# Optimization experiments

Hardware: AMD Instinct MI355X
Metric: run time of the kernel (lower is better)

## Reference

```python
"""Two layers of a hybrid parallel-head-group diffusion backbone over latent grid tokens with a context prefix.

Inputs: x (BATCH, SEQ, D_MODEL) noisy latent tokens on a GRID_W-wide grid; c (BATCH, D_MODEL) conditioning vector;
ctx (BATCH, CTX_LEN, D_MODEL) context tokens; c_ctx (D_MODEL,) learned context modulation vector; per-layer weights stacked on a leading DEPTH axis.
Output: (BATCH, SEQ, D_MODEL) latent stream after DEPTH layers.
Each layer: adaLN-modulated sandwich-RMSNorm sub-layers. The mixer sub-layer uses one combined input projection whose columns are partitioned
into three parallel head groups (GQA softmax attention with QK-RMSNorm and 2-D axial rotary, bidirectional chunkwise retention, bidirectional
Mamba-2 SSD); group outputs are concatenated into one output projection. The channel sub-layer is a squared-ReLU MLP.
"""
import jax
import jax.numpy as jnp
from jax import lax
import numpy as np

D_MODEL = 1024
BATCH = 8
SEQ = 2048
DEPTH = 2

GRID_W = 64
CTX_LEN = 256
HEAD_DIM = 64
H_ATT = 6
H_KV = 2
H_RET = 4
H_SSD = 6
SSD_GROUPS = 2
SSD_STATE = 128
SSD_CONV = 5
D_ATT = H_ATT * HEAD_DIM
D_KV = H_KV * HEAD_DIM
D_RET = H_RET * HEAD_DIM
D_SSD = H_SSD * HEAD_DIM
D_XBC = D_SSD + 2 * SSD_GROUPS * SSD_STATE
D_MIX = D_ATT + D_RET + D_SSD
D_FF = 4 * D_MODEL
IN_SPLITS = (D_ATT, D_KV, D_KV, D_RET, D_RET, D_RET, D_RET, D_SSD, D_XBC, 2 * H_SSD)
D_IN = sum(IN_SPLITS)
Q_BLOCK = 128
CHUNK = 128
ROPE_THETA = 10000.0
EPS = 1e-6
F32 = jnp.float32


def rmsnorm(x, g):
    xf = x.astype(F32)
    y = xf * lax.rsqrt(jnp.mean(xf * xf, axis=-1, keepdims=True) + EPS)
    return (y * g.astype(F32)).astype(x.dtype)


def grid_rope(n):
    rows = n // GRID_W
    row = jnp.broadcast_to(jnp.arange(rows)[:, None], (rows, GRID_W)).reshape(n)
    col = jnp.broadcast_to(jnp.arange(GRID_W)[None, :], (rows, GRID_W)).reshape(n)
    half = HEAD_DIM // 2
    inv_freq = ROPE_THETA ** (-jnp.arange(0, half, 2, dtype=F32) / half)
    ang = jnp.stack([row, col], axis=-1).astype(F32)[:, :, None] * inv_freq
    ang = jnp.concatenate([ang, ang], axis=-1)
    return jnp.cos(ang), jnp.sin(ang)


def apply_rope(x, cos, sin):
    b, n, h, d = x.shape
    xr = x.astype(F32).reshape(b, n, h, 2, d // 2)
    x1, x2 = jnp.split(xr, 2, axis=-1)
    rot = jnp.concatenate([-x2, x1], axis=-1)
    out = xr * cos[:, None] + rot * sin[:, None]
    return out.reshape(b, n, h, d).astype(x.dtype)


def depthwise_conv(x, w, b):
    y = lax.conv_general_dilated(x, w[:, None, :].astype(x.dtype), window_strides=(1,),
                                 padding=[(SSD_CONV // 2, SSD_CONV // 2)],
                                 dimension_numbers=('NWC', 'WIO', 'NWC'),
                                 feature_group_count=x.shape[-1])
    return y + b.astype(x.dtype)


def chunked_recurrence(q, k, v, log_a, s0, strict):
    b, h, l, n = q.shape
    p = v.shape[-1]
    nc = l // CHUNK
    qc = q.astype(F32).reshape(b, h, nc, CHUNK, n)
    kc = k.astype(F32).reshape(b, h, nc, CHUNK, n)
    vc = v.astype(F32).reshape(b, h, nc, CHUNK, p)
    cum = jnp.cumsum(log_a.astype(F32).reshape(b, h, nc, CHUNK), axis=-1)
    idx = jnp.arange(CHUNK)
    mask = (idx[:, None] > idx[None, :]) if strict else (idx[:, None] >= idx[None, :])
    decay = jnp.exp(jnp.where(mask, cum[..., :, None] - cum[..., None, :], -jnp.inf))
    scores = jnp.einsum('bhcin,bhcjn->bhcij', qc, kc) * decay
    y_intra = jnp.einsum('bhcij,bhcjp->bhcip', scores, vc)
    last = cum[..., -1:]
    d_state = jnp.einsum('bhcj,bhcjn,bhcjp->bhcnp', jnp.exp(last - cum), kc, vc)
    chunk_decay = jnp.exp(last[..., 0])

    def step(s, inp):
        dec, ds = inp
        return dec[..., None, None] * s + ds, s

    s_final, s_in = lax.scan(step, s0.astype(F32),
                             (jnp.moveaxis(chunk_decay, 2, 0), jnp.moveaxis(d_state, 2, 0)))
    s_in = jnp.moveaxis(s_in, 0, 2)
    y_inter = jnp.exp(cum)[..., None] * jnp.einsum('bhcin,bhcnp->bhcip', qc, s_in)
    return (y_intra + y_inter).reshape(b, h, l, p), s_final


def final_state(k, v, log_a):
    cum = jnp.cumsum(log_a.astype(F32), axis=-1)
    w = jnp.exp(cum[..., -1:] - cum)
    return jnp.einsum('bhl,bhln,bhlp->bhnp', w, k.astype(F32), v.astype(F32))


def bidirectional_recurrence(q, ks, v, las, qc, kcs, vc, lacs, need_ctx_out):
    bsz, h, _, n_state = q.shape
    p = v.shape[-1]
    y_dirs = []
    yc_dirs = []
    for direction in range(2):
        rev = direction == 1
        fl = (lambda t: jnp.flip(t, axis=2)) if rev else (lambda t: t)
        if need_ctx_out:
            yc_d, s_ctx = chunked_recurrence(fl(qc), fl(kcs[direction]), fl(vc), fl(lacs[direction]),
                                             jnp.zeros((bsz, h, n_state, p), F32), rev)
            yc_dirs.append(fl(yc_d))
        else:
            s_ctx = final_state(fl(kcs[direction]), fl(vc), fl(lacs[direction]))
        y_d, _ = chunked_recurrence(fl(q), fl(ks[direction]), fl(v), fl(las[direction]), s_ctx, rev)
        y_dirs.append(fl(y_d))
    y = (y_dirs[0] + y_dirs[1]).astype(v.dtype)
    if not need_ctx_out:
        return y, None
    return y, (yc_dirs[0] + yc_dirs[1]).astype(vc.dtype)


def sdpa(qh, keys, vals):
    b, lq = qh.shape[:2]
    qg = qh.reshape(b, lq, H_KV, H_ATT // H_KV, HEAD_DIM)
    s = jnp.einsum('bqkgd,bskd->bkgqs', qg, keys).astype(F32) * (HEAD_DIM ** -0.5)
    pr = jax.nn.softmax(s, axis=-1).astype(vals.dtype)
    o = jnp.einsum('bkgqs,bskd->bqkgd', pr, vals)
    return o.reshape(b, lq, D_ATT)


def attention_mixer(q, k, v, qc, kc, vc, qn_g, kn_g, cos, sin, need_ctx_out):
    b, n, _ = q.shape
    lc = kc.shape[1]
    q = apply_rope(rmsnorm(q.reshape(b, n, H_ATT, HEAD_DIM), qn_g), cos, sin)
    k = apply_rope(rmsnorm(k.reshape(b, n, H_KV, HEAD_DIM), kn_g), cos, sin)
    kc = rmsnorm(kc.reshape(b, lc, H_KV, HEAD_DIM), kn_g)
    vc = vc.reshape(b, lc, H_KV, HEAD_DIM)
    keys = jnp.concatenate([k, kc], axis=1)
    vals = jnp.concatenate([v.reshape(b, n, H_KV, HEAD_DIM), vc], axis=1)
    nb = n // Q_BLOCK
    q_blocks = jnp.moveaxis(q.reshape(b, nb, Q_BLOCK, H_ATT, HEAD_DIM), 1, 0)
    out = lax.map(lambda qb: sdpa(qb, keys, vals), q_blocks)
    out = jnp.moveaxis(out, 0, 1).reshape(b, n, D_ATT)
    if not need_ctx_out:
        return out, None
    out_c = sdpa(rmsnorm(qc.reshape(b, lc, H_ATT, HEAD_DIM), qn_g), kc, vc)
    return out, out_c


def head_groupnorm(y, gain, bias):
    mu = jnp.mean(y, axis=-1, keepdims=True)
    var = jnp.mean(jnp.square(y - mu), axis=-1, keepdims=True)
    yn = (y - mu) * lax.rsqrt(var + EPS)
    b, h, l, p = y.shape
    yn = jnp.transpose(yn, (0, 2, 1, 3)).reshape(b, l, h * p)
    return yn * gain.astype(F32) + bias.astype(F32)


def retention_mixer(q, k, v, g, qc, kc, vc, gc, decay_logit, gn_g, gn_b, cos, sin, need_ctx_out):
    b, n, _ = q.shape
    lc = qc.shape[1]
    heads = lambda t: t.reshape(t.shape[0], t.shape[1], H_RET, HEAD_DIM)
    bhld = lambda t: jnp.transpose(t, (0, 2, 1, 3))
    kscale = HEAD_DIM ** -0.5
    q = bhld(apply_rope(heads(q), cos, sin))
    k = bhld(apply_rope(heads(k), cos, sin)) * kscale
    v = bhld(heads(v))
    qc = bhld(heads(qc))
    kc = bhld(heads(kc)) * kscale
    vc = bhld(heads(vc))
    log_gamma = jax.nn.log_sigmoid(decay_logit.astype(F32))
    las = tuple(jnp.broadcast_to(log_gamma[d][None, :, None], (b, H_RET, n)) for d in range(2))
    lacs = tuple(jnp.broadcast_to(log_gamma[d][None, :, None], (b, H_RET, lc)) for d in range(2))
    y, yc = bidirectional_recurrence(q, (k, k), v, las, qc, (kc, kc), vc, lacs, need_ctx_out)
    out = (head_groupnorm(y.astype(F32), gn_g, gn_b) * jax.nn.silu(g.astype(F32))).astype(g.dtype)
    if not need_ctx_out:
        return out, None
    out_c = (head_groupnorm(yc.astype(F32), gn_g, gn_b) * jax.nn.silu(gc.astype(F32))).astype(gc.dtype)
    return out, out_c


def ssd_prep(xbc, dt_raw, conv_w, conv_b, dt_bias, a_log):
    b, l, _ = xbc.shape
    xbc = jax.nn.silu(depthwise_conv(xbc, conv_w, conv_b))
    xs, bm, cm = jnp.split(xbc, [D_SSD, D_SSD + SSD_GROUPS * SSD_STATE], axis=-1)
    rep = H_SSD // SSD_GROUPS
    xs = jnp.transpose(xs.reshape(b, l, H_SSD, HEAD_DIM), (0, 2, 1, 3))
    bm = jnp.repeat(jnp.transpose(bm.reshape(b, l, SSD_GROUPS, SSD_STATE), (0, 2, 1, 3)), rep, axis=1)
    cm = jnp.repeat(jnp.transpose(cm.reshape(b, l, SSD_GROUPS, SSD_STATE), (0, 2, 1, 3)), rep, axis=1)
    dt = jax.nn.softplus(dt_raw.astype(F32).reshape(b, l, 2, H_SSD) + dt_bias.astype(F32))
    dt = jnp.transpose(dt, (2, 0, 3, 1))
    a = -jnp.exp(a_log.astype(F32))
    las = tuple(dt[d] * a[d][None, :, None] for d in range(2))
    ks = tuple(bm.astype(F32) * dt[d][..., None] for d in range(2))
    return xs, cm, ks, las


def ssd_finish(y, xs, z, d_skip, norm_g):
    y = y + d_skip.astype(y.dtype)[None, :, None, None] * xs
    b, _, l, _ = y.shape
    y = jnp.transpose(y, (0, 2, 1, 3)).reshape(b, l, D_SSD)
    return rmsnorm(y * jax.nn.silu(z), norm_g)


def ssd_mixer(z, xbc, dt_raw, zc, xbcc, dtc_raw, conv_w, conv_b, dt_bias, a_log, d_skip, norm_g, need_ctx_out):
    xs, cm, ks, las = ssd_prep(xbc, dt_raw, conv_w, conv_b, dt_bias, a_log)
    xsc, cmc, ksc, lasc = ssd_prep(xbcc, dtc_raw, conv_w, conv_b, dt_bias, a_log)
    y, yc = bidirectional_recurrence(cm, ks, xs, las, cmc, ksc, xsc, lasc, need_ctx_out)
    out = ssd_finish(y, xs, z, d_skip, norm_g)
    if not need_ctx_out:
        return out, None
    return out, ssd_finish(yc, xsc, zc, d_skip, norm_g)


def squared_relu_mlp(h, w1, w2):
    return jnp.square(jax.nn.relu(h @ w1)) @ w2


def trunk_layer(x, xc, mod, mod_c, norm_g, w_in, w_out, qn_g, kn_g, ret_decay, ret_gn_g, ret_gn_b,
                conv_w, conv_b, dt_bias, a_log, d_skip, ssd_norm_g, w_ff1, w_ff2, cos, sin, need_ctx_out):
    sh1, sc1, g1, sh2, sc2, g2 = jnp.split(mod, 6, axis=-1)
    csh1, csc1, cg1, csh2, csc2, cg2 = jnp.split(mod_c, 6, axis=-1)
    split_idx = np.cumsum(IN_SPLITS)[:-1].tolist()
    h = rmsnorm(x, norm_g[0]) * (1 + sc1[:, None]) + sh1[:, None]
    hc = rmsnorm(xc, norm_g[0]) * (1 + csc1) + csh1
    qa, ka, va, qr, kr, vr, gr, z, xbc, dt = jnp.split(h @ w_in, split_idx, axis=-1)
    qac, kac, vac, qrc, krc, vrc, grc, zc, xbcc, dtc = jnp.split(hc @ w_in, split_idx, axis=-1)
    att, att_c = attention_mixer(qa, ka, va, qac, kac, vac, qn_g, kn_g, cos, sin, need_ctx_out)
    ret, ret_c = retention_mixer(qr, kr, vr, gr, qrc, krc, vrc, grc, ret_decay, ret_gn_g, ret_gn_b,
                                 cos, sin, need_ctx_out)
    ssd, ssd_c = ssd_mixer(z, xbc, dt, zc, xbcc, dtc, conv_w, conv_b, dt_bias, a_log, d_skip, ssd_norm_g,
                           need_ctx_out)
    o = jnp.concatenate([att, ret, ssd], axis=-1) @ w_out
    x = x + g1[:, None] * rmsnorm(o, norm_g[1])
    h2 = rmsnorm(x, norm_g[2]) * (1 + sc2[:, None]) + sh2[:, None]
    x = x + g2[:, None] * rmsnorm(squared_relu_mlp(h2, w_ff1, w_ff2), norm_g[3])
    if need_ctx_out:
        oc = jnp.concatenate([att_c, ret_c, ssd_c], axis=-1) @ w_out
        xc = xc + cg1 * rmsnorm(oc, norm_g[1])
        h2c = rmsnorm(xc, norm_g[2]) * (1 + csc2) + csh2
        xc = xc + cg2 * rmsnorm(squared_relu_mlp(h2c, w_ff1, w_ff2), norm_g[3])
    return x, xc


def setup_inputs(seed: int = 0) -> dict:
    key = jax.random.key(seed)
    ks = jax.random.split(key, 24)
    nrm = lambda k, shape, s: jax.random.normal(k, shape, F32) * s
    gamma = 1.0 - 2.0 ** (-5.0 - jnp.arange(H_RET, dtype=F32))
    ret_logit = jnp.log(gamma) - jnp.log1p(-gamma)
    dt0 = jnp.exp(jax.random.uniform(ks[15], (DEPTH, 2, H_SSD), F32, jnp.log(1e-3), jnp.log(1e-1)))
    return {
        'x': nrm(ks[0], (BATCH, SEQ, D_MODEL), 1.0),
        'c': nrm(ks[1], (BATCH, D_MODEL), 1.0),
        'ctx': nrm(ks[2], (BATCH, CTX_LEN, D_MODEL), 1.0),
        'c_ctx': nrm(ks[3], (D_MODEL,), 1.0),
        'w_mod': nrm(ks[4], (DEPTH, D_MODEL, 6 * D_MODEL), 0.5 * D_MODEL ** -0.5),
        'b_mod': nrm(ks[5], (DEPTH, 6 * D_MODEL), 0.01),
        'norm_g': 1.0 + nrm(ks[6], (DEPTH, 4, D_MODEL), 0.05),
        'w_in': nrm(ks[7], (DEPTH, D_MODEL, D_IN), D_MODEL ** -0.5),
        'w_out': nrm(ks[8], (DEPTH, D_MIX, D_MODEL), D_MIX ** -0.5),
        'q_norm_g': 1.0 + nrm(ks[9], (DEPTH, HEAD_DIM), 0.05),
        'k_norm_g': 1.0 + nrm(ks[10], (DEPTH, HEAD_DIM), 0.05),
        'ret_decay_logit': ret_logit + nrm(ks[11], (DEPTH, 2, H_RET), 0.05),
        'ret_gn_g': 1.0 + nrm(ks[12], (DEPTH, D_RET), 0.05),
        'ret_gn_b': nrm(ks[13], (DEPTH, D_RET), 0.01),
        'ssd_conv_w': nrm(ks[14], (DEPTH, SSD_CONV, D_XBC), SSD_CONV ** -0.5),
        'ssd_conv_b': nrm(ks[16], (DEPTH, D_XBC), 0.01),
        'ssd_dt_bias': dt0 + jnp.log(-jnp.expm1(-dt0)),
        'ssd_a_log': jnp.log(jax.random.uniform(ks[17], (DEPTH, 2, H_SSD), F32, 1.0, 16.0)),
        'ssd_d': 1.0 + nrm(ks[18], (DEPTH, H_SSD), 0.1),
        'ssd_norm_g': 1.0 + nrm(ks[19], (DEPTH, D_SSD), 0.05),
        'w_ff1': nrm(ks[20], (DEPTH, D_MODEL, D_FF), D_MODEL ** -0.5),
        'w_ff2': nrm(ks[21], (DEPTH, D_FF, D_MODEL), D_FF ** -0.5),
    }


def reference(x, c, ctx, c_ctx, w_mod, b_mod, norm_g, w_in, w_out, q_norm_g, k_norm_g, ret_decay_logit,
              ret_gn_g, ret_gn_b, ssd_conv_w, ssd_conv_b, ssd_dt_bias, ssd_a_log, ssd_d, ssd_norm_g,
              w_ff1, w_ff2):
    n = x.shape[1]
    cos, sin = grid_rope(n)
    sc = jax.nn.silu(c)
    scc = jax.nn.silu(c_ctx)
    xc = ctx
    for layer in range(DEPTH):
        mod = sc @ w_mod[layer] + b_mod[layer]
        mod_c = scc @ w_mod[layer] + b_mod[layer]
        x, xc = trunk_layer(x, xc, mod, mod_c, norm_g[layer], w_in[layer], w_out[layer],
                            q_norm_g[layer], k_norm_g[layer], ret_decay_logit[layer],
                            ret_gn_g[layer], ret_gn_b[layer], ssd_conv_w[layer], ssd_conv_b[layer],
                            ssd_dt_bias[layer], ssd_a_log[layer], ssd_d[layer], ssd_norm_g[layer],
                            w_ff1[layer], w_ff2[layer], cos, sin, layer < DEPTH - 1)
    return x
```

## Files before the change

kernel.hip:

```cpp
#include <hip/hip_runtime.h>
#include <hip/hip_bf16.h>
#include <cstdio>
#include <cstdint>
#ifndef MK_PER_PHASE
#define MK_PER_PHASE 0
#endif
namespace pg8 {
#define PG8_LAS __attribute__((address_space(3)))
typedef unsigned short bf16_t;
typedef short bf16x8 __attribute__((ext_vector_type(8)));
typedef float f32x4 __attribute__((ext_vector_type(4)));
typedef unsigned u32x4 __attribute__((ext_vector_type(4)));
constexpr int BM = 256, BK = 64, HALF = 128, HTB = HALF * BK * 2  , STAGE_BYTES = 8 * HTB, NXCD = 8, WGM = 4;

__host__ __device__ __forceinline__ int lds_byte(int r, int c) { const int st = (r >> 4) * 2 + (c >> 5), rr = r & 15, cc = c & 31, ob = rr * 64 + cc * 2; return st * 1024 + (ob ^ (((ob >> 9) & 1) << 5)); }
__host__ __device__ __forceinline__ void stage_rc(int b, int& R, int& C) { const int st = b / 1024, sb = b % 1024, swz = sb ^ (((sb >> 9) & 1) << 5); R = (st >> 1) * 16 + swz / 64; C = (st & 1) * 32 + (swz % 64) / 2; }
__host__ __device__ __forceinline__ int perm32(int rho) { const int n = rho >> 4, i = rho & 15; return 8 * (i >> 2) + 4 * n + (i & 3); }

struct Unit { int pm, pn, ko, ks, nkt; };
struct Gemm { const bf16_t* A; const bf16_t* Bt; int M, N, K, ld; };

struct StaticOrder {
    int nM, nN, nwg, G, c, nkt;
    __host__ __device__ void init(int M, int N, int G_, int c_, int nkt_) { nM = M / BM; nN = N / BM; nwg = nM * nN; G = G_; c = c_; nkt = nkt_; }
    __host__ __device__ bool next(int i, Unit& u) const {
        const long L = (long)i * G + c; if (L >= nwg) return false;
        int wgid = (int)L; { const int q = nwg / NXCD, r = nwg % NXCD, xcd = wgid % NXCD, off = wgid / NXCD; wgid = (xcd < r ? xcd * (q + 1) : r * (q + 1) + (xcd - r) * q) + off; }
        const int nig = WGM * nN, gid = wgid / nig, fm = gid * WGM, gsz = (nM - fm) < WGM ? (nM - fm) : WGM;
        u.pm = fm + ((wgid % nig) % gsz); u.pn = (wgid % nig) / gsz; u.ko = 0; u.ks = -1; u.nkt = nkt; return true;
    }
    __device__ __forceinline__ void a_ready(const Unit&) const {}
    __device__ __forceinline__ void done(const Unit&) const {}
};

struct SplitKOrder {
    int pm0, npm, nN, nks, kslice, G, c;
    __host__ __device__ void init(int pm0_, int npm_, int nN_, int nks_, int kslice_, int G_, int c_) { pm0 = pm0_; npm = npm_; nN = nN_; nks = nks_; kslice = kslice_; G = G_; c = c_; }
    __host__ __device__ bool next(int i, Unit& u) const {
        const long L = (long)i * G + c; if (L >= (long)npm * nN * nks) return false;
        const int l = (int)L, ks = l / (npm * nN), t = l % (npm * nN);
        u.pn = t / npm; u.pm = pm0 + t % npm; u.ks = ks; u.ko = ks * kslice; u.nkt = kslice / BK; return true;
    }
    __device__ __forceinline__ void a_ready(const Unit&) const {}
    __device__ __forceinline__ void done(const Unit&) const {}
};
struct ComboOrder {
    StaticOrder s; SplitKOrder k; int rs;
    __host__ __device__ void init(const StaticOrder& s_, const SplitKOrder& k_) { s = s_; k = k_; rs = (s.nwg + s.G - 1) / s.G; }
    __host__ __device__ bool next(int i, Unit& u) const { if (i < rs) return s.next(i, u); return k.next(i - rs, u); }
    __device__ __forceinline__ void a_ready(const Unit&) const {}
    __device__ __forceinline__ void done(const Unit&) const {}
};
__device__ __forceinline__ unsigned cvt_pk_bf16(float lo, float hi) { unsigned r; asm volatile("v_cvt_pk_bf16_f32 %0, %1, %2" : "=v"(r) : "v"(lo), "v"(hi)); return r; }
__device__ __forceinline__ void st16_wt(void* p, u32x4 v) { asm volatile("global_store_dwordx4 %0, %1, off sc1\n\ts_nop 1" :: "v"(p), "v"(v) : "memory"); }
template <int ACT> struct EpiStore {
    static constexpr bool PERM = true, AFTER_DRAIN = false;
    bf16_t* O; int ldc; bf16_t* Os; size_t slab; int row_sub;
    __device__ __forceinline__ void operator()(const f32x4 (&acc)[2][2][4][2], const Unit& u, int wr, int wc, int fr, int fq) const {
        const int row0 = u.pm * BM + wr * 64 + fr - (u.ks < 0 ? 0 : row_sub); const int col0 = u.pn * BM + wc * 32 + 8 * fq; bf16_t* Ob = u.ks < 0 ? O : Os + (size_t)u.ks * slab;
#pragma unroll
        for (int ai = 0; ai < 2; ++ai)
#pragma unroll
            for (int m = 0; m < 4; ++m) { bf16_t* rowp = Ob + (size_t)(row0 + ai * HALF + m * 16) * ldc + col0;
#pragma unroll
                for (int bj = 0; bj < 2; ++bj) { f32x4 v0 = acc[ai][bj][m][0], v1 = acc[ai][bj][m][1];
                    if (ACT == 2) {
#pragma unroll
                        for (int e = 0; e < 4; ++e) { float a = v0[e] > 0.f ? v0[e] : 0.f; v0[e] = a * a; float b = v1[e] > 0.f ? v1[e] : 0.f; v1[e] = b * b; } }
                    u32x4 w; w.x = cvt_pk_bf16(v0[0], v0[1]); w.y = cvt_pk_bf16(v0[2], v0[3]); w.z = cvt_pk_bf16(v1[0], v1[1]); w.w = cvt_pk_bf16(v1[2], v1[3]);
                    st16_wt(rowp + bj * HALF, w); } }
    }
};
template <class Epi, class Sched, bool ALIGN_EPI = false, bool SP2 = false>
__device__ __forceinline__ void gemm_phase(PG8_LAS unsigned char* lds, const Gemm g, const Sched& S, const Epi& E) {
    const int tid = threadIdx.x, wid = __builtin_amdgcn_readfirstlane(tid >> 6), lane = tid & 63, wr = wid >> 2, wc = wid & 3, fr = lane & 15, fq = lane >> 4;
    const int K = g.ld;
    unsigned voffA[2], voffB[2];
#pragma unroll
    for (int i = 0; i < 2; ++i) { int R, C; stage_rc(tid * 16 + i * 8192, R, C); const int Rb = Epi::PERM ? ((R & ~31) + perm32(R & 31)) : R;
        voffA[i] = (unsigned)(R * K + C) * 2u; voffB[i] = (unsigned)(Rb * K + C) * 2u; }
    const size_t kstep = (size_t)(BK * 2);
    const size_t hstep = (size_t)HALF * K * 2;
    const size_t tstep = 2 * hstep;
    const unsigned ldsw = (unsigned)wid * 1024u;
    const int aoff = lds_byte(wr * 64 + fr, fq * 8), boff = lds_byte(wc * 32 + fr, fq * 8);
#define PG8_SA(b, h) (((b) * 2 + (h)) * HTB)
#define PG8_SB(b, h) ((4 + (b) * 2 + (h)) * HTB)
#define PG8_STAGE(bufoff, gbase, voff) do { _Pragma("unroll") for (int _i = 0; _i < 2; ++_i) \
        __builtin_amdgcn_global_load_lds((const unsigned*)((const char*)(gbase) + (voff)[_i]), (PG8_LAS unsigned*)(lds + (bufoff) + ldsw + _i * 8192), 16, 0, 0); } while (0)
#define PG8_LDA(dst, b, h) do { _Pragma("unroll") for (int m = 0; m < 4; ++m) _Pragma("unroll") for (int k = 0; k < 2; ++k) dst[m][k] = *(const PG8_LAS bf16x8*)(lds + PG8_SA(b, h) + aoff + m * 2048 + k * 1024); } while (0)
#define PG8_LDB(dst, b, h) do { _Pragma("unroll") for (int n = 0; n < 2; ++n) _Pragma("unroll") for (int k = 0; k < 2; ++k) dst[n][k] = *(const PG8_LAS bf16x8*)(lds + PG8_SB(b, h) + boff + n * 2048 + k * 1024); } while (0)
#define PG8_MMA(ai, bj, At, Bt) do { __builtin_amdgcn_s_setprio(1); _Pragma("unroll") for (int m = 0; m < 4; ++m) _Pragma("unroll") for (int n = 0; n < 2; ++n) _Pragma("unroll") for (int k = 0; k < 2; ++k) \
        acc[ai][bj][m][n] = __builtin_amdgcn_mfma_f32_16x16x32_bf16(Bt[n][k], At[m][k], acc[ai][bj][m][n], 0, 0, 0); __builtin_amdgcn_s_setprio(0); } while (0)
#define PG8_WAIT_V(n) asm volatile("s_waitcnt vmcnt(" #n ")" ::: "memory")
#define PG8_WAIT_L(n) asm volatile("s_waitcnt lgkmcnt(" #n ")" ::: "memory")
#define PG8_BAR __builtin_amdgcn_s_barrier()
#define PG8_SCHED __builtin_amdgcn_sched_barrier(0)
    Unit cur, nxt; int ui = 0;
    if (!S.next(0, cur)) return;
    f32x4 acc[2][2][4][2];
#pragma unroll
    for (int a = 0; a < 2; ++a)
#pragma unroll
        for (int b = 0; b < 2; ++b)
#pragma unroll
            for (int m = 0; m < 4; ++m)
#pragma unroll
                for (int n = 0; n < 2; ++n) acc[a][b][m][n] = (f32x4){0.f, 0.f, 0.f, 0.f};
    bf16x8 At[4][2], B0[2][2], B1[2][2];
    const char* cA = (const char*)g.A + (size_t)cur.pm * tstep + (size_t)cur.ko * 2; const char* cB = (const char*)g.Bt + (size_t)cur.pn * tstep + (size_t)cur.ko * 2;
    S.a_ready(cur);
    if constexpr (SP2) {
        PG8_STAGE(PG8_SB(0, 0), cB, voffB); PG8_STAGE(PG8_SB(0, 1), cB + hstep, voffB); PG8_STAGE(PG8_SA(0, 0), cA, voffA); PG8_STAGE(PG8_SA(0, 1), cA + hstep, voffA);
        if (wr == 1) PG8_BAR;
        PG8_WAIT_V(2); PG8_BAR;
        PG8_STAGE(PG8_SB(1, 0), cB + kstep, voffB); PG8_STAGE(PG8_SA(1, 0), cA + kstep, voffA); PG8_STAGE(PG8_SB(1, 1), cB + hstep + kstep, voffB);
        PG8_WAIT_V(6); PG8_BAR;
    } else {
        PG8_STAGE(PG8_SB(0, 0), cB, voffB); PG8_STAGE(PG8_SA(0, 0), cA, voffA); PG8_STAGE(PG8_SB(0, 1), cB + hstep, voffB); PG8_STAGE(PG8_SA(0, 1), cA + hstep, voffA);
        if (wr == 1) PG8_BAR;
        PG8_WAIT_V(4); PG8_BAR;
        PG8_STAGE(PG8_SB(1, 0), cB + kstep, voffB); PG8_STAGE(PG8_SA(1, 0), cA + kstep, voffA); PG8_STAGE(PG8_SB(1, 1), cB + hstep + kstep, voffB);
        PG8_WAIT_V(6); PG8_BAR;
    }
    for (;;) {
        const bool has_next = S.next(ui + 1, nxt); const int nt = cur.nkt;
        const char* nA = has_next ? (const char*)g.A + (size_t)nxt.pm * tstep + (size_t)nxt.ko * 2 : cA; const char* nB = has_next ? (const char*)g.Bt + (size_t)nxt.pn * tstep + (size_t)nxt.ko * 2 : cB;
        for (int t = 0; t < nt; t += 2) {
            const bool last = (t == nt - 2);
            const char* a1 = cA + (size_t)(t + 1) * kstep;
            const char* a2 = last ? nA : cA + (size_t)(t + 2) * kstep; const char* b2 = last ? nB : cB + (size_t)(t + 2) * kstep;
            const char* a3 = a2 + kstep; const char* b3 = b2 + kstep;
            if (last && has_next) S.a_ready(nxt);
            if constexpr (SP2) {
            PG8_LDB(B0, 0, 0); PG8_LDB(B1, 0, 1); PG8_SCHED; PG8_LDA(At, 0, 0); PG8_STAGE(PG8_SA(1, 1), a1 + hstep, voffA);
            PG8_WAIT_V(8); PG8_WAIT_L(0); PG8_BAR; PG8_MMA(0, 0, At, B0); PG8_MMA(0, 1, At, B1); PG8_BAR; PG8_SCHED;
            PG8_LDA(At, 0, 1); PG8_STAGE(PG8_SB(0, 0), b2, voffB); PG8_STAGE(PG8_SB(0, 1), b2 + hstep, voffB); PG8_STAGE(PG8_SA(0, 0), a2, voffA);
            PG8_WAIT_V(8); PG8_WAIT_L(0); PG8_BAR; PG8_MMA(1, 0, At, B0); PG8_MMA(1, 1, At, B1); PG8_BAR; PG8_SCHED;
            PG8_LDB(B0, 1, 0); PG8_LDB(B1, 1, 1); PG8_SCHED; PG8_LDA(At, 1, 0); PG8_STAGE(PG8_SA(0, 1), a2 + hstep, voffA);
            PG8_WAIT_V(8); PG8_WAIT_L(0); PG8_BAR; PG8_MMA(0, 0, At, B0); PG8_MMA(0, 1, At, B1); PG8_BAR; PG8_SCHED;
            PG8_LDA(At, 1, 1); PG8_STAGE(PG8_SB(1, 0), b3, voffB); PG8_STAGE(PG8_SB(1, 1), b3 + hstep, voffB); PG8_STAGE(PG8_SA(1, 0), a3, voffA);
            PG8_WAIT_V(8); PG8_WAIT_L(0); PG8_BAR; PG8_MMA(1, 0, At, B0); PG8_MMA(1, 1, At, B1); PG8_BAR; PG8_SCHED;
            } else {
            PG8_LDB(B0, 0, 0); PG8_SCHED; PG8_LDA(At, 0, 0); PG8_STAGE(PG8_SA(1, 1), a1 + hstep, voffA);
            PG8_WAIT_L(8); PG8_BAR; PG8_WAIT_L(0); PG8_MMA(0, 0, At, B0); PG8_BAR; PG8_SCHED;
            PG8_LDB(B1, 0, 1); PG8_STAGE(PG8_SB(0, 0), b2, voffB);
            PG8_BAR; PG8_WAIT_L(0); PG8_MMA(0, 1, At, B1); PG8_BAR;
            PG8_LDA(At, 0, 1); PG8_STAGE(PG8_SA(0, 0), a2, voffA);
            PG8_BAR; PG8_WAIT_L(0); PG8_MMA(1, 0, At, B0); PG8_BAR; PG8_SCHED;
            PG8_STAGE(PG8_SB(0, 1), b2 + hstep, voffB);
            PG8_WAIT_V(6); PG8_BAR; PG8_MMA(1, 1, At, B1); PG8_BAR;
            PG8_LDB(B0, 1, 0); PG8_SCHED; PG8_LDA(At, 1, 0); PG8_STAGE(PG8_SA(0, 1), a2 + hstep, voffA);
            PG8_WAIT_L(8); PG8_BAR; PG8_WAIT_L(0); PG8_MMA(0, 0, At, B0); PG8_BAR; PG8_SCHED;
            PG8_LDB(B1, 1, 1); PG8_STAGE(PG8_SB(1, 0), b3, voffB);
            PG8_BAR; PG8_WAIT_L(0); PG8_MMA(0, 1, At, B1); PG8_BAR;
            PG8_LDA(At, 1, 1); PG8_STAGE(PG8_SA(1, 0), a3, voffA);
            PG8_BAR; PG8_WAIT_L(0); PG8_MMA(1, 0, At, B0); PG8_BAR; PG8_SCHED;
            PG8_STAGE(PG8_SB(1, 1), b3 + hstep, voffB);
            PG8_WAIT_V(6); PG8_BAR; PG8_MMA(1, 1, At, B1); PG8_BAR;
            }
        }
        if constexpr (ALIGN_EPI) { if (wr == 0) PG8_BAR; }
        if constexpr (!Epi::AFTER_DRAIN) { E(acc, cur, wr, wc, fr, fq); S.done(cur); }
        if (!has_next) break;
#pragma unroll
        for (int a = 0; a < 2; ++a)
#pragma unroll
            for (int b = 0; b < 2; ++b)
#pragma unroll
                for (int m = 0; m < 4; ++m)
#pragma unroll
                    for (int n = 0; n < 2; ++n) acc[a][b][m][n] = (f32x4){0.f, 0.f, 0.f, 0.f};
        cur = nxt; cA = nA; cB = nB; ++ui;
        if constexpr (ALIGN_EPI) { if (wr == 1) PG8_BAR; }
    }
    PG8_WAIT_V(0);
    if constexpr (!ALIGN_EPI) { if (wr == 0) PG8_BAR; }
    PG8_BAR;
    if constexpr (Epi::AFTER_DRAIN) { E.fused(acc, cur, wr, wc, fr, fq, lds, wid, lane); S.done(cur); }
#undef PG8_SA
#undef PG8_SB
#undef PG8_STAGE
#undef PG8_LDA
#undef PG8_LDB
#undef PG8_MMA
#undef PG8_WAIT_V
#undef PG8_WAIT_L
#undef PG8_BAR
#undef PG8_SCHED
}
}
constexpr int NWAVES = 8;
#ifndef MK_PER_PHASE
#define MK_PER_PHASE 0
#endif
constexpr int N_PHASES = 20;

constexpr int NBATCH = 8, SEQ = 2048, LCTX = 256, DM = 1024, MLAT = NBATCH * SEQ, MCTX = NBATCH * LCTX, MALL = MLAT + MCTX;
constexpr int NPROJ = 3072, DIN = 2956, DFF = 4096;
constexpr int C_QA = 0, C_KA = 384, C_VA = 512, C_QR = 640, C_KR = 896, C_VR = 1152, C_GR = 1408, C_Z = 1664, C_XBC = 2048, C_DT = 2944;
constexpr int XBW = 896;
constexpr float EPS = 1e-6f;
constexpr float QSCALE = 0.125f * 1.4426950408889634f;
constexpr float LOG2E = 1.4426950408889634f;

constexpr size_t MiB = 1u << 20;
constexpr size_t WS_CTL = 0, CTL_ZERO_BYTES = 128 * 1024;
constexpr size_t WS_MOD = 1 * MiB;
constexpr size_t WS_WIN = 2 * MiB, WS_WOUT = 8 * MiB, WS_W1 = 10 * MiB, WS_W2 = 18 * MiB;
constexpr size_t WS_XN = 26 * MiB;
constexpr size_t WS_BIG = 62 * MiB;
constexpr size_t WS_XBC2 = 170 * MiB;
constexpr size_t WS_DTLA = 202 * MiB;
constexpr size_t WS_XC = 206 * MiB;
constexpr size_t WS_XB = 214 * MiB;
constexpr size_t WS_END = 256 * MiB;
static_assert(WS_BIG + (size_t)MALL * NPROJ * 2 <= WS_XBC2 && WS_XBC2 + (size_t)MALL * XBW * 2 <= WS_DTLA && WS_DTLA + (size_t)MALL * 24 * 4 <= WS_XC, "ws map 1");
static_assert(WS_BIG + (size_t)MALL * DFF * 2 <= WS_XC && WS_XB + (size_t)MLAT * DM * 2 <= WS_END && WS_XN + (size_t)MALL * DM * 2 <= WS_BIG, "ws map 2");
constexpr int CW_TMO = 0, CW_CODE = 1, CW_BAR = 4096, CW_QUEUE = 16384, CW_FLAGS = 20480;

constexpr int RING_OFF = 0, RING_BYTES = 131072;
constexpr int LDS_BYTES = 147456;
constexpr int LDSCTL_OFF = LDS_BYTES - 512, MISC_OFF = LDSCTL_OFF + 320;

#define GAS __attribute__((address_space(1)))
#define LAS __attribute__((address_space(3)))
typedef unsigned short bf16;
typedef unsigned v4u __attribute__((ext_vector_type(4)));
typedef unsigned v2u __attribute__((ext_vector_type(2)));
typedef float f32x4 __attribute__((ext_vector_type(4)));
typedef float f32x2 __attribute__((ext_vector_type(2)));
typedef float f32x16 __attribute__((ext_vector_type(16)));
typedef short bf16x8 __attribute__((ext_vector_type(8)));
typedef short s16x4 __attribute__((ext_vector_type(4)));
typedef __bf16 bf16x2_t __attribute__((ext_vector_type(2)));
typedef GAS unsigned gu32;
#define RLX_AGENT __ATOMIC_RELAXED, __HIP_MEMORY_SCOPE_AGENT
#define LDS_WAIT() asm volatile("s_waitcnt lgkmcnt(0)" ::: "memory")
#define VM_WAIT() asm volatile("s_waitcnt vmcnt(0)" ::: "memory")
__device__ __forceinline__ unsigned f2bf(float f) { unsigned u = __builtin_bit_cast(unsigned, f); return (u + 0x7fffu + ((u >> 16) & 1u)) >> 16; }
__device__ __forceinline__ unsigned pk2(float lo, float hi) { f32x2 v = {lo, hi}; bf16x2_t b = __builtin_convertvector(v, bf16x2_t); return __builtin_bit_cast(unsigned, b); }
__device__ __forceinline__ float bflo(unsigned u) { return __builtin_bit_cast(float, u << 16); }
__device__ __forceinline__ float bfhi(unsigned u) { return __builtin_bit_cast(float, u & 0xffff0000u); }
__device__ __forceinline__ float bf1(bf16 h) { return __builtin_bit_cast(float, (unsigned)h << 16); }
__device__ __forceinline__ float silu_f(float x) { return x / (1.f + expf(-x)); }
__device__ __forceinline__ float wave_sum(float v) {
#pragma unroll
    for (int o = 1; o < 64; o <<= 1) v += __shfl_xor(v, o);
    return v;
}
__device__ __forceinline__ float sum16(float v) {
    v += __shfl_xor(v, 1); v += __shfl_xor(v, 2); v += __shfl_xor(v, 4); v += __shfl_xor(v, 8); return v;
}
typedef short v4i16_t __attribute__((ext_vector_type(4)));
__device__ __forceinline__ s16x4 tr16(const LAS unsigned char* p) { return __builtin_bit_cast(s16x4, __builtin_amdgcn_ds_read_tr16_b64_v4i16((LAS v4i16_t*)p)); }
__device__ __forceinline__ float max3f(float a, float b, float c) { float r; asm("v_max3_f32 %0, %1, %2, %3" : "=v"(r) : "v"(a), "v"(b), "v"(c)); return r; }
#define CAT8(lo, hi) __builtin_shufflevector(lo, hi, 0, 1, 2, 3, 4, 5, 6, 7)
#define MFMA16(a, b, c) __builtin_amdgcn_mfma_f32_16x16x32_bf16((a), (b), (c), 0, 0, 0)
#define MFMA32(a, b, c) __builtin_amdgcn_mfma_f32_32x32x16_bf16((a), (b), (c), 0, 0, 0)

#define XB_TMO      128
#define XB_XCNT(j)  (256  + 64 * (j))
#define XB_XSUB(j)  (1280 + 64 * (j))
#define XB_XGEN(j)  (2304 + 64 * (j))
#define XB_TOP      3328
#define XB_TOPGEN   3392
#define XCD_BAR_WORDS 3456
#define XB_SPIN_CAP (1u << 18)

__device__ __forceinline__ unsigned xb_ld(unsigned* p)              { return __hip_atomic_load(p, __ATOMIC_RELAXED, __HIP_MEMORY_SCOPE_AGENT); }
__device__ __forceinline__ unsigned xb_add(unsigned* p, unsigned v) { return __hip_atomic_fetch_add(p, v, __ATOMIC_RELAXED, __HIP_MEMORY_SCOPE_AGENT); }
__device__ __forceinline__ unsigned xb_xcc_id() { return (unsigned)__builtin_amdgcn_s_getreg((3 << 11) | 20) & 0xFu; }
#define XB_SPIN(cond, bar) do { unsigned _sp = 0; while (cond) { __builtin_amdgcn_s_sleep(1); \
    if ((++_sp & 255u) == 0u) { if (xb_ld(&(bar)[XB_TMO])) break; if (_sp > XB_SPIN_CAP) { atomicAdd(&(bar)[XB_TMO], 1u); break; } } } } while (0)

struct XcdBarrier {
    unsigned* bar; unsigned x;
    volatile LAS unsigned* st;
};

__device__ __forceinline__ XcdBarrier xcd_barrier_post(unsigned* bar, volatile LAS unsigned* st) {
    XcdBarrier b; b.bar = bar; b.x = xb_xcc_id(); b.st = st;
    if (threadIdx.x == 0) (void)xb_add(&bar[XB_XCNT(b.x)], 1u);
    return b;
}
__device__ __forceinline__ void xcd_barrier_complete(unsigned* bar, unsigned x, unsigned& nloc, unsigned& nx) {
    const unsigned G = gridDim.x * gridDim.y * gridDim.z;
    unsigned sum, cnt, mine, sp = 0u;
    for (;;) {
        sum = 0u; cnt = 0u; mine = 0u;
#pragma unroll
        for (unsigned j = 0; j < 16; ++j) { const unsigned c = xb_ld(&bar[XB_XCNT(j)]); sum += c; cnt += (c > 0u) ? 1u : 0u; mine = (j == x) ? c : mine; }
        if (sum == G) break;
        __builtin_amdgcn_s_sleep(1);
        if ((++sp & 255u) == 0u) { if (xb_ld(&bar[XB_TMO])) break; if (sp > XB_SPIN_CAP) { atomicAdd(&bar[XB_TMO], 1u); break; } }
    }
    nloc = mine > 0u ? mine : 1u; nx = cnt > 0u ? cnt : 1u;
}

__device__ __forceinline__ void xcd_barrier(const XcdBarrier& b) {
    asm volatile("s_waitcnt vmcnt(0)" ::: "memory");
    __syncthreads();
    if (threadIdx.x == 0) {
        unsigned* bar = b.bar;
        __builtin_amdgcn_s_waitcnt(0);
        unsigned nloc = b.st[0], nx = b.st[1];
        if (nloc == 0u) { xcd_barrier_complete(bar, b.x, nloc, nx); b.st[0] = nloc; b.st[1] = nx; }
        const unsigned old = xb_add(&bar[XB_XSUB(b.x)], 1u);
        const unsigned gen = old / nloc;
        if (old + 1u == (gen + 1u) * nloc) {
            __builtin_amdgcn_fence(__ATOMIC_RELEASE, "agent");
            asm volatile("s_waitcnt vmcnt(0)" ::: "memory");
            const unsigned og = xb_add(&bar[XB_TOP], 1u);
            const unsigned tg = og / nx;
            if (og + 1u == (tg + 1u) * nx) xb_add(&bar[XB_TOPGEN], 1u);
            else XB_SPIN(xb_ld(&bar[XB_TOPGEN]) == tg, bar);
            __builtin_amdgcn_fence(__ATOMIC_ACQUIRE, "agent");
            xb_add(&bar[XB_XGEN(b.x)], 1u);
            asm volatile("s_waitcnt vmcnt(0)" ::: "memory");
        } else {
            XB_SPIN(xb_ld(&bar[XB_XGEN(b.x)]) == gen, bar);
            __builtin_amdgcn_fence(__ATOMIC_ACQUIRE, "agent");
            asm volatile("s_waitcnt vmcnt(0)" ::: "memory");
        }
    }
    __syncthreads();
}
struct Frame {
    LAS unsigned char* lds;
    volatile LAS unsigned* MISC;
    gu32* ctl;
    int tid, lane, wave;
    int vcu, G;
};
struct Args { const float* in[22]; float* out; unsigned char* ws; int ph_lo, ph_hi, li, pad; };

__host__ __device__ __forceinline__ int proj_natural(int pos) {
    if (pos >= 1152) return pos;
    if (pos >= 1024) return pos - 512;
    const int tile = pos >> 8, bj = (pos >> 7) & 1, wc = (pos >> 5) & 3, dim = 32 * bj + (pos & 31);
    const int base = tile == 0 ? wc * 64 : tile == 1 ? (wc < 2 ? (4 + wc) * 64 : C_KA + (wc - 2) * 64) : tile == 2 ? C_QR + wc * 64 : C_KR + wc * 64;
    return base + dim;
}
__device__ __forceinline__ void transpose_item(const float* W, int K, int Nreal, int nblk, bf16* WT, LAS float* scr, int item, int lane, bool permw = false) {
    const int kb = item / nblk, nb = item % nblk, k0 = 64 * kb, n0 = 32 * nb;
    const int nn = (permw ? proj_natural(n0) : n0) + (lane & 31); const bool okn = nn < Nreal; const int nnc = okn ? nn : Nreal - 1;
    float wv[32];
#pragma unroll
    for (int i = 0; i < 32; ++i) { const int kk = 2 * i + (lane >> 5); wv[i] = __builtin_nontemporal_load((const GAS float*)W + (size_t)(k0 + kk) * Nreal + nnc); }
#pragma unroll
    for (int i = 0; i < 32; ++i) { const int kk = 2 * i + (lane >> 5); scr[kk * 33 + (lane & 31)] = okn ? wv[i] : 0.f; }
    LDS_WAIT(); asm volatile("" ::: "memory");
    const int c = lane & 7;
#pragma unroll
    for (int j = 0; j < 4; ++j) { const int n = (lane >> 3) + 8 * j; const LAS float* s = scr + (8 * c) * 33 + n;
        v4u o; o.x = pk2(s[0 * 33], s[1 * 33]); o.y = pk2(s[2 * 33], s[3 * 33]); o.z = pk2(s[4 * 33], s[5 * 33]); o.w = pk2(s[6 * 33], s[7 * 33]);
        *(GAS v4u*)(WT + (size_t)(n0 + n) * K + k0 + 8 * c) = o; }
    LDS_WAIT(); asm volatile("" ::: "memory");
}
__device__ __forceinline__ void convert_weights(Frame& F, const Args& A, int layer, int part) {
    LAS float* scr = (LAS float*)(F.lds + RING_OFF + F.wave * 16384);
    const int gw = F.vcu * NWAVES + F.wave, NGW = F.G * NWAVES;
    const float* Win = A.in[7] + (size_t)layer * DM * DIN; const float* Wout = A.in[8] + (size_t)layer * DM * DM;
    const float* W1 = A.in[20] + (size_t)layer * DM * DFF; const float* W2 = A.in[21] + (size_t)layer * DFF * DM;
    bf16* Win_t = (bf16*)(A.ws + WS_WIN); bf16* Wout_t = (bf16*)(A.ws + WS_WOUT); bf16* W1_t = (bf16*)(A.ws + WS_W1); bf16* W2_t = (bf16*)(A.ws + WS_W2);
    constexpr int I_IN = (DM / 64) * (NPROJ / 32), I_OUT = (DM / 64) * (DM / 32), I_1 = (DM / 64) * (DFF / 32), I_2 = (DFF / 64) * (DM / 32);
    if (part == 0) { for (int it = gw; it < I_IN; it += NGW) transpose_item(Win, DM, DIN, NPROJ / 32, Win_t, scr, it, F.lane, true); return; }
    if (part == 2) {
        const int h0 = (MALL / 256) * (DFF / 256) - 4 * F.G; const int w0 = (h0 > 0 && h0 < F.G) ? h0 : 0; if ((int)blockIdx.x < w0) return;
        for (int it = ((int)blockIdx.x - w0) * NWAVES + F.wave; it < I_IN; it += (F.G - w0) * NWAVES) transpose_item(Win, DM, DIN, NPROJ / 32, Win_t, scr, it, F.lane, true);
        return; }
    const int idle0 = (MALL / 256) * (NPROJ / 256) - 3 * F.G;
    const int w0 = (idle0 > 0 && idle0 < F.G) ? idle0 : 0; if ((int)blockIdx.x < w0) return;
    for (int it = ((int)blockIdx.x - w0) * NWAVES + F.wave; it < I_OUT + I_1 + I_2; it += (F.G - w0) * NWAVES) {
        int r = it;
        if (r < I_OUT) { transpose_item(Wout, DM, DM, DM / 32, Wout_t, scr, r, F.lane); continue; } r -= I_OUT;
        if (r < I_1) { transpose_item(W1, DM, DFF, DFF / 32, W1_t, scr, r, F.lane); continue; } r -= I_1;
        transpose_item(W2, DFF, DM, DM / 32, W2_t, scr, r, F.lane);
    }
}
__device__ __forceinline__ void mod_phase(Frame& F, const Args& A) {
    LAS float* sact = (LAS float*)(F.lds + RING_OFF);
    LAS float* red = (LAS float*)(F.lds + RING_OFF + 36864);
    float* MOD = (float*)(A.ws + WS_MOD);
    bool have = false;
    for (int unit = F.vcu; unit < 2 * 96; unit += F.G) {
        if (!have) {
            for (int i = F.tid; i < 9 * 1024; i += NWAVES * 64) { const int r = i >> 10, k = i & 1023; const float v = r < 8 ? A.in[1][r * DM + k] : A.in[3][k]; sact[i] = silu_f(v); }
            __syncthreads(); have = true;
        }
        const int layer = unit / 96, cb = unit % 96;
        const float* W = A.in[4] + (size_t)layer * DM * 6144 + cb * 64 + F.lane;
        float acc[9];
#pragma unroll
        for (int r = 0; r < 9; ++r) acc[r] = 0.f;
        for (int kk0 = 0; kk0 < 128; kk0 += 32) { float wv[32];
#pragma unroll
            for (int j = 0; j < 32; ++j) wv[j] = __builtin_nontemporal_load((const GAS float*)W + (size_t)(F.wave * 128 + kk0 + j) * 6144);
#pragma unroll
            for (int j = 0; j < 32; ++j) { const int k = F.wave * 128 + kk0 + j;
#pragma unroll
                for (int r = 0; r < 9; ++r) acc[r] += sact[r * 1024 + k] * wv[j]; } }
#pragma unroll
        for (int r = 0; r < 9; ++r) red[(F.wave * 9 + r) * 64 + F.lane] = acc[r];
        __syncthreads();
        for (int i = F.tid; i < 576; i += NWAVES * 64) { const int r = i >> 6, l = i & 63; float s = 0.f;
#pragma unroll
            for (int w = 0; w < 8; ++w) s += red[(w * 9 + r) * 64 + l];
            MOD[(size_t)(layer * 9 + r) * 6144 + cb * 64 + l] = s + A.in[5][layer * 6144 + cb * 64 + l]; }
        __syncthreads();
    }
    __syncthreads();
}

struct RowPass {
    const void* xs_lat; const float* xs_ctx; const bf16* o; void* xd_lat; float* xd_ctx; bf16* xn;
    const float* gate; const float* ngo; const float* ngx; const float* scale; const float* shift; int M; const bf16* oslab;
};
__device__ __forceinline__ f32x4 bf4(v2u w) { return (f32x4){bflo(w.x), bfhi(w.x), bflo(w.y), bfhi(w.y)}; }
template <int NR, int XS, int XD>
__device__ __forceinline__ void row_pass_rows(const RowPass& P, const int (&mr)[NR], int lane) {
    f32x4 v[NR][4], ov[NR][4]; int mrow[NR]; bool lat[NR];
#pragma unroll
    for (int q = 0; q < NR; ++q) { const int m = mr[q]; lat[q] = m < MLAT; mrow[q] = lat[q] ? (m >> 11) : 8;
        if (XS == 1 && lat[q]) { const v2u* xr = (const v2u*)((const bf16*)P.xs_lat + (size_t)m * DM);
#pragma unroll
            for (int j = 0; j < 4; ++j) v[q][j] = bf4(__builtin_nontemporal_load(xr + lane + 64 * j));
        } else { const float* xr = lat[q] ? (const float*)P.xs_lat + (size_t)m * DM : P.xs_ctx + (size_t)(m - MLAT) * DM;
#pragma unroll
            for (int j = 0; j < 4; ++j) v[q][j] = __builtin_nontemporal_load((const f32x4*)xr + lane + 64 * j); } }
    if (P.o) {
#pragma unroll
        for (int q = 0; q < NR; ++q) { const int m = mr[q];
            if (!lat[q] && P.oslab) {
#pragma unroll
                for (int j = 0; j < 4; ++j) ov[q][j] = (f32x4){0.f, 0.f, 0.f, 0.f};
                v2u sw[8][4];
#pragma unroll
                for (int ks = 0; ks < 8; ++ks) { const v2u* orow = (const v2u*)(P.oslab + ((size_t)ks * MCTX + (m - MLAT)) * DM);
#pragma unroll
                    for (int j = 0; j < 4; ++j) sw[ks][j] = __builtin_nontemporal_load(orow + lane + 64 * j); }
#pragma unroll
                for (int ks = 0; ks < 8; ++ks)
#pragma unroll
                    for (int j = 0; j < 4; ++j) ov[q][j] = ov[q][j] + bf4(sw[ks][j]);
            } else { const v2u* orow = (const v2u*)(P.o + (size_t)m * DM);
#pragma unroll
                for (int j = 0; j < 4; ++j) { const v2u w = __builtin_nontemporal_load(orow + lane + 64 * j); ov[q][j] = bf4(w); } } }
        float ss[NR];
#pragma unroll
        for (int q = 0; q < NR; ++q) { ss[q] = 0.f;
#pragma unroll
            for (int j = 0; j < 4; ++j) ss[q] += (ov[q][j].x * ov[q][j].x + ov[q][j].y * ov[q][j].y) + (ov[q][j].z * ov[q][j].z + ov[q][j].w * ov[q][j].w); }
#pragma unroll
        for (int o = 1; o < 64; o <<= 1) {
#pragma unroll
            for (int q = 0; q < NR; ++q) ss[q] += __shfl_xor(ss[q], o); }
#pragma unroll
        for (int q = 0; q < NR; ++q) { const float rstd = rsqrtf(ss[q] * (1.f / DM) + EPS);
#pragma unroll
            for (int j = 0; j < 4; ++j) { const f32x4 g4 = ((const f32x4*)(P.gate + (size_t)mrow[q] * 6144))[lane + 64 * j]; const f32x4 n4 = ((const f32x4*)P.ngo)[lane + 64 * j];
                v[q][j] = v[q][j] + g4 * ((ov[q][j] * rstd) * n4); } }
    }
#pragma unroll
    for (int q = 0; q < NR; ++q) { const int m = mr[q];
        if (lat[q]) {
            if (P.xd_lat) {
                if (XD == 1) { v2u* xd = (v2u*)((bf16*)P.xd_lat + (size_t)m * DM);
#pragma unroll
                    for (int j = 0; j < 4; ++j) { v2u w; w.x = pk2(v[q][j].x, v[q][j].y); w.y = pk2(v[q][j].z, v[q][j].w); __builtin_nontemporal_store(w, xd + lane + 64 * j); }
                } else { float* xd = (float*)P.xd_lat + (size_t)m * DM;
#pragma unroll
                    for (int j = 0; j < 4; ++j) __builtin_nontemporal_store(v[q][j], (f32x4*)xd + lane + 64 * j); } }
        } else if (P.xd_ctx) { float* xd = P.xd_ctx + (size_t)(m - MLAT) * DM;
#pragma unroll
            for (int j = 0; j < 4; ++j) __builtin_nontemporal_store(v[q][j], (f32x4*)xd + lane + 64 * j); } }
    if (P.xn) {
        float ss[NR];
#pragma unroll
        for (int q = 0; q < NR; ++q) { ss[q] = 0.f;
#pragma unroll
            for (int j = 0; j < 4; ++j) ss[q] += (v[q][j].x * v[q][j].x + v[q][j].y * v[q][j].y) + (v[q][j].z * v[q][j].z + v[q][j].w * v[q][j].w); }
#pragma unroll
        for (int o = 1; o < 64; o <<= 1) {
#pragma unroll
            for (int q = 0; q < NR; ++q) ss[q] += __shfl_xor(ss[q], o); }
#pragma unroll
        for (int q = 0; q < NR; ++q) { const float rstd = rsqrtf(ss[q] * (1.f / DM) + EPS); v2u* xo = (v2u*)(P.xn + (size_t)mr[q] * DM);
#pragma unroll
            for (int j = 0; j < 4; ++j) { const f32x4 n4 = ((const f32x4*)P.ngx)[lane + 64 * j]; const f32x4 sc = ((const f32x4*)(P.scale + (size_t)mrow[q] * 6144))[lane + 64 * j];
                const f32x4 sh = ((const f32x4*)(P.shift + (size_t)mrow[q] * 6144))[lane + 64 * j];
                const f32x4 y = ((v[q][j] * rstd) * n4) * (sc + 1.f) + sh; v2u w; w.x = pk2(y.x, y.y); w.y = pk2(y.z, y.w); xo[lane + 64 * j] = w; } }
    }
}
template <int XS> struct RowRaw;
template <> struct RowRaw<0> { f32x4 x[2][4]; v2u o[2][4]; };
template <> struct RowRaw<1> { v2u x[2][4]; v2u o[2][4]; };
template <int XS>
__device__ __forceinline__ void row_raw_load(const RowPass& P, RowRaw<XS>& R, int m0, int m1, int lane) {
    const int mr[2] = {m0, m1};
#pragma unroll
    for (int q = 0; q < 2; ++q) {
        if constexpr (XS == 1) { const v2u* xr = (const v2u*)((const bf16*)P.xs_lat + (size_t)mr[q] * DM);
#pragma unroll
            for (int j = 0; j < 4; ++j) R.x[q][j] = __builtin_nontemporal_load(xr + lane + 64 * j);
        } else { const float* xr = (const float*)P.xs_lat + (size_t)mr[q] * DM;
#pragma unroll
            for (int j = 0; j < 4; ++j) R.x[q][j] = __builtin_nontemporal_load((const f32x4*)xr + lane + 64 * j); }
        if (P.o) { const v2u* orow = (const v2u*)(P.o + (size_t)mr[q] * DM);
#pragma unroll
            for (int j = 0; j < 4; ++j) R.o[q][j] = __builtin_nontemporal_load(orow + lane + 64 * j); } }
}
template <int XS, int XD>
__device__ __forceinline__ void row_raw_compute(const RowPass& P, const RowRaw<XS>& R, int m0, int m1, int lane) {
    const int mr[2] = {m0, m1}; f32x4 v[2][4];
#pragma unroll
    for (int q = 0; q < 2; ++q)
#pragma unroll
        for (int j = 0; j < 4; ++j) { if constexpr (XS == 1) v[q][j] = bf4(R.x[q][j]); else v[q][j] = R.x[q][j]; }
    if (P.o) {
        f32x4 ov[2][4]; float ss[2];
#pragma unroll
        for (int q = 0; q < 2; ++q) { ss[q] = 0.f;
#pragma unroll
            for (int j = 0; j < 4; ++j) { ov[q][j] = bf4(R.o[q][j]);
                ss[q] += (ov[q][j].x * ov[q][j].x + ov[q][j].y * ov[q][j].y) + (ov[q][j].z * ov[q][j].z + ov[q][j].w * ov[q][j].w); } }
#pragma unroll
        for (int o = 1; o < 64; o <<= 1) { ss[0] += __shfl_xor(ss[0], o); ss[1] += __shfl_xor(ss[1], o); }
#pragma unroll
        for (int q = 0; q < 2; ++q) { const float rstd = rsqrtf(ss[q] * (1.f / DM) + EPS); const int mrow = mr[q] >> 11;
#pragma unroll
            for (int j = 0; j < 4; ++j) { const f32x4 g4 = ((const f32x4*)(P.gate + (size_t)mrow * 6144))[lane + 64 * j]; const f32x4 n4 = ((const f32x4*)P.ngo)[lane + 64 * j];
                v[q][j] = v[q][j] + g4 * ((ov[q][j] * rstd) * n4); } }
    }
    if (P.xd_lat) {
#pragma unroll
        for (int q = 0; q < 2; ++q)
#pragma unroll
            for (int j = 0; j < 4; ++j) {
                if constexpr (XD == 1) { v2u w; w.x = pk2(v[q][j].x, v[q][j].y); w.y = pk2(v[q][j].z, v[q][j].w); __builtin_nontemporal_store(w, (v2u*)((bf16*)P.xd_lat + (size_t)mr[q] * DM) + lane + 64 * j); }
                else __builtin_nontemporal_store(v[q][j], (f32x4*)((float*)P.xd_lat + (size_t)mr[q] * DM) + lane + 64 * j); } }
    if (P.xn) {
        float ss[2];
#pragma unroll
        for (int q = 0; q < 2; ++q) { ss[q] = 0.f;
#pragma unroll
            for (int j = 0; j < 4; ++j) ss[q] += (v[q][j].x * v[q][j].x + v[q][j].y * v[q][j].y) + (v[q][j].z * v[q][j].z + v[q][j].w * v[q][j].w); }
#pragma unroll
        for (int o = 1; o < 64; o <<= 1) { ss[0] += __shfl_xor(ss[0], o); ss[1] += __shfl_xor(ss[1], o); }
#pragma unroll
        for (int q = 0; q < 2; ++q) { const float rstd = rsqrtf(ss[q] * (1.f / DM) + EPS); const int mrow = mr[q] >> 11; v2u* xo = (v2u*)(P.xn + (size_t)mr[q] * DM);
#pragma unroll
            for (int j = 0; j < 4; ++j) { const f32x4 n4 = ((const f32x4*)P.ngx)[lane + 64 * j]; const f32x4 sc = ((const f32x4*)(P.scale + (size_t)mrow * 6144))[lane + 64 * j];
                const f32x4 sh = ((const f32x4*)(P.shift + (size_t)mrow * 6144))[lane + 64 * j];
                const f32x4 y = ((v[q][j] * rstd) * n4) * (sc + 1.f) + sh; v2u w; w.x = pk2(y.x, y.y); w.y = pk2(y.z, y.w); xo[lane + 64 * j] = w; } }
    }
}
template <int XS, int XD>
__device__ __forceinline__ void row_raw_compute1(const RowPass& P, const RowRaw<XS>& R, const int q, int m, int lane) {
    f32x4 v[4];
#pragma unroll
    for (int j = 0; j < 4; ++j) { if constexpr (XS == 1) v[j] = bf4(R.x[q][j]); else v[j] = R.x[q][j]; }
    const int mrow = m >> 11;
    if (P.o) {
        f32x4 ov[4]; float ss = 0.f;
#pragma unroll
        for (int j = 0; j < 4; ++j) { ov[j] = bf4(R.o[q][j]); ss += (ov[j].x * ov[j].x + ov[j].y * ov[j].y) + (ov[j].z * ov[j].z + ov[j].w * ov[j].w); }
#pragma unroll
        for (int o = 1; o < 64; o <<= 1) ss += __shfl_xor(ss, o);
        const float rstd = rsqrtf(ss * (1.f / DM) + EPS);
#pragma unroll
        for (int j = 0; j < 4; ++j) { const f32x4 g4 = ((const f32x4*)(P.gate + (size_t)mrow * 6144))[lane + 64 * j]; const f32x4 n4 = ((const f32x4*)P.ngo)[lane + 64 * j];
            v[j] = v[j] + g4 * ((ov[j] * rstd) * n4); }
    }
    if (P.xd_lat) {
#pragma unroll
        for (int j = 0; j < 4; ++j) {
            if constexpr (XD == 1) { v2u w; w.x = pk2(v[j].x, v[j].y); w.y = pk2(v[j].z, v[j].w); __builtin_nontemporal_store(w, (v2u*)((bf16*)P.xd_lat + (size_t)m * DM) + lane + 64 * j); }
            else __builtin_nontemporal_store(v[j], (f32x4*)((float*)P.xd_lat + (size_t)m * DM) + lane + 64 * j); } }
    if (P.xn) {
        float ss = 0.f;
#pragma unroll
        for (int j = 0; j < 4; ++j) ss += (v[j].x * v[j].x + v[j].y * v[j].y) + (v[j].z * v[j].z + v[j].w * v[j].w);
#pragma unroll
        for (int o = 1; o < 64; o <<= 1) ss += __shfl_xor(ss, o);
        const float rstd = rsqrtf(ss * (1.f / DM) + EPS); v2u* xo = (v2u*)(P.xn + (size_t)m * DM);
#pragma unroll
        for (int j = 0; j < 4; ++j) { const f32x4 n4 = ((const f32x4*)P.ngx)[lane + 64 * j]; const f32x4 sc = ((const f32x4*)(P.scale + (size_t)mrow * 6144))[lane + 64 * j];
            const f32x4 sh = ((const f32x4*)(P.shift + (size_t)mrow * 6144))[lane + 64 * j];
            const f32x4 y = ((v[j] * rstd) * n4) * (sc + 1.f) + sh; v2u w; w.x = pk2(y.x, y.y); w.y = pk2(y.z, y.w); xo[lane + 64 * j] = w; }
    }
}
template <int XS, int XD, bool QUAD = (XS == 1)>
__device__ __forceinline__ void row_pass(Frame& F, const RowPass& P) {
    const int gw = F.vcu * NWAVES + F.wave, NGW = F.G * NWAVES, lane = F.lane;
    const int Ml = P.M < MLAT ? P.M : MLAT;
    int m = gw;
    if constexpr (QUAD) {
        if (m + 3 * NGW < Ml) {
            RowRaw<XS> c0, c1; row_raw_load<XS>(P, c0, m, m + NGW, lane); row_raw_load<XS>(P, c1, m + 2 * NGW, m + 3 * NGW, lane);
            for (;;) {
                const int mn = m + 4 * NGW; const bool more = mn + 3 * NGW < Ml;
                RowRaw<XS> n0, n1;
                if (more) { row_raw_load<XS>(P, n0, mn, mn + NGW, lane); row_raw_load<XS>(P, n1, mn + 2 * NGW, mn + 3 * NGW, lane); }
                row_raw_compute1<XS, XD>(P, c0, 0, m, lane); row_raw_compute1<XS, XD>(P, c0, 1, m + NGW, lane);
                row_raw_compute1<XS, XD>(P, c1, 0, m + 2 * NGW, lane); row_raw_compute1<XS, XD>(P, c1, 1, m + 3 * NGW, lane);
                m = mn;
                if (!more) break;
                c0 = n0; c1 = n1;
            }
        }
    }
    if (m + NGW < Ml) {
        RowRaw<XS> cur; row_raw_load<XS>(P, cur, m, m + NGW, lane);
        for (;;) {
            const int mn = m + 2 * NGW; const bool more = mn + NGW < Ml;
            RowRaw<XS> nxt;
            if (more) row_raw_load<XS>(P, nxt, mn, mn + NGW, lane);
            row_raw_compute<XS, XD>(P, cur, m, m + NGW, lane);
            m = mn;
            if (!more) break;
            cur = nxt;
        }
    }
    for (; m < P.M; m += NGW) { const int mr[1] = {m}; row_pass_rows<1, XS, XD>(P, mr, lane); }
}

constexpr int ROPE_LDS_OFF = 131072;
__device__ __forceinline__ void fill_rope_table(Frame& F) {
    LAS float* tab = (LAS float*)(F.lds + ROPE_LDS_OFF);
    for (int i = F.tid; i < 1024; i += NWAVES * 64) { const int pos = i >> 4, j = i & 15; const float rev = (float)pos * exp2f(-(float)j * 0.83048202372184058696f) * 0.15915494309189533577f; const float fr = rev - floorf(rev);
        tab[2 * i] = __builtin_amdgcn_cosf(fr); tab[2 * i + 1] = __builtin_amdgcn_sinf(fr); }
    __syncthreads();
}
struct EpiProj {
    static constexpr bool PERM = true, AFTER_DRAIN = false;
    bf16* O; const float* qn; const float* kn; const LAS float* rope;
    __device__ __forceinline__ void operator()(const pg8::f32x4 (&acc)[2][2][4][2], const pg8::Unit& u, int wr, int wc, int fr, int fq) const {
        const int row0 = u.pm * 256 + wr * 64 + fr;
        if (u.pn >= 4) {
#pragma unroll
            for (int ai = 0; ai < 2; ++ai)
#pragma unroll
                for (int m = 0; m < 4; ++m) { bf16* rowp = O + (size_t)(row0 + ai * 128 + m * 16) * NPROJ;
#pragma unroll
                    for (int bj = 0; bj < 2; ++bj) { const int pos = u.pn * 256 + bj * 128 + wc * 32 + 8 * fq; const int col = pos < 1152 ? pos - 512 : pos;
                        const pg8::f32x4 v0 = acc[ai][bj][m][0], v1 = acc[ai][bj][m][1];
                        v4u w; w.x = pk2(v0[0], v0[1]); w.y = pk2(v0[2], v0[3]); w.z = pk2(v1[0], v1[1]); w.w = pk2(v1[2], v1[3]);
                        *(v4u*)(rowp + col) = w; } }
            return;
        }
        const int pn = u.pn; const bool att = pn < 2, iskatt = (pn == 1) && (wc >= 2), lat = u.pm < MLAT / 256;
        const int hb = pn == 0 ? wc * 64 : pn == 1 ? (wc < 2 ? (4 + wc) * 64 : C_KA + (wc - 2) * 64) : pn == 2 ? C_QR + wc * 64 : C_KR + wc * 64;
        const float scl = att ? (iskatt ? 1.f : QSCALE) : (pn == 3 ? 0.125f : 1.f);
        float gn[2][8];
        { const float* gp = iskatt ? kn : qn;
#pragma unroll
          for (int bj = 0; bj < 2; ++bj) { const f32x4 a = *(const f32x4*)(gp + 32 * bj + 8 * fq), b = *(const f32x4*)(gp + 32 * bj + 8 * fq + 4);
              gn[bj][0] = a.x; gn[bj][1] = a.y; gn[bj][2] = a.z; gn[bj][3] = a.w; gn[bj][4] = b.x; gn[bj][5] = b.y; gn[bj][6] = b.z; gn[bj][7] = b.w; } }
        const bool up = (fq >> 1) & 1; const int jb = 8 * (fq & 1);
#pragma unroll
        for (int ai = 0; ai < 2; ++ai)
#pragma unroll
            for (int m = 0; m < 4; ++m) {
                const int r = row0 + ai * 128 + m * 16; float x[2][8];
#pragma unroll
                for (int bj = 0; bj < 2; ++bj)
#pragma unroll
                    for (int e = 0; e < 8; ++e) x[bj][e] = acc[ai][bj][m][e >> 2][e & 3];
                if (att) { float ss = 0.f;
#pragma unroll
                    for (int bj = 0; bj < 2; ++bj)
#pragma unroll
                        for (int e = 0; e < 8; ++e) ss += x[bj][e] * x[bj][e];
                    ss += __shfl_xor(ss, 16); ss += __shfl_xor(ss, 32);
                    const float rstd = rsqrtf(ss * (1.f / 64.f) + EPS);
#pragma unroll
                    for (int bj = 0; bj < 2; ++bj)
#pragma unroll
                        for (int e = 0; e < 8; ++e) x[bj][e] = (x[bj][e] * rstd) * gn[bj][e]; }
                if (lat) { const int t = r & (SEQ - 1);
#pragma unroll
                    for (int bj = 0; bj < 2; ++bj) { const int pos = bj ? (t & 63) : (t >> 6); const LAS f32x4* tp = (const LAS f32x4*)(rope + (pos * 16 + jb) * 2);
                        const f32x4 t0 = tp[0], t1 = tp[1], t2 = tp[2], t3 = tp[3];
                        const float cs[8] = {t0.x, t0.z, t1.x, t1.z, t2.x, t2.z, t3.x, t3.z}, sn[8] = {t0.y, t0.w, t1.y, t1.w, t2.y, t2.w, t3.y, t3.w};
#pragma unroll
                        for (int e = 0; e < 8; ++e) { const float pr = __shfl_xor(x[bj][e], 32); x[bj][e] = up ? (x[bj][e] * cs[e] + pr * sn[e]) : (x[bj][e] * cs[e] - pr * sn[e]); } } }
                bf16* rowp = O + (size_t)r * NPROJ + hb + 8 * fq;
#pragma unroll
                for (int bj = 0; bj < 2; ++bj) { v4u w; w.x = pk2(x[bj][0] * scl, x[bj][1] * scl); w.y = pk2(x[bj][2] * scl, x[bj][3] * scl); w.z = pk2(x[bj][4] * scl, x[bj][5] * scl); w.w = pk2(x[bj][6] * scl, x[bj][7] * scl);
                    *(v4u*)(rowp + 32 * bj) = w; }
            }
    }
};
__device__ __forceinline__ void prep_rows(const Args& A, unsigned char* ws, int layer, int rowbase, int nrows, int gt, int NGT) {
    bf16* PROJ = (bf16*)(ws + WS_BIG); bf16* XBC2 = (bf16*)(ws + WS_XBC2); float* DTLA = (float*)(ws + WS_DTLA);
    {
        const float* cw = A.in[14] + (size_t)layer * 5 * XBW; const float* cb = A.in[15] + (size_t)layer * XBW;
        constexpr int NCH = XBW / 8; const int NIT = (nrows / 16) * NCH;
        for (int it = gt; it < NIT; it += NGT) {
            const int run = it / NCH, ch = it % NCH, c0 = ch * 8, row0 = rowbase + run * 16;
            const int sbeg = row0 < MLAT ? (row0 & ~(SEQ - 1)) : MLAT + ((row0 - MLAT) & ~(LCTX - 1));
            const int send = sbeg + (row0 < MLAT ? SEQ : LCTX);
            float w[5][8], bias[8];
#pragma unroll
            for (int t = 0; t < 5; ++t) { const f32x4 a = *(const f32x4*)(cw + t * XBW + c0), b = *(const f32x4*)(cw + t * XBW + c0 + 4);
                w[t][0] = a.x; w[t][1] = a.y; w[t][2] = a.z; w[t][3] = a.w; w[t][4] = b.x; w[t][5] = b.y; w[t][6] = b.z; w[t][7] = b.w; }
            { const f32x4 a = *(const f32x4*)(cb + c0), b = *(const f32x4*)(cb + c0 + 4); bias[0] = a.x; bias[1] = a.y; bias[2] = a.z; bias[3] = a.w; bias[4] = b.x; bias[5] = b.y; bias[6] = b.z; bias[7] = b.w; }
            v4u rows[20];
#pragma unroll
            for (int t = 0; t < 20; ++t) { const int r = row0 - 2 + t; const bool in = (r >= sbeg && r < send); const int rc = in ? r : row0; const unsigned mk = in ? 0xffffffffu : 0u;
                v4u v = __builtin_nontemporal_load((const v4u*)(PROJ + (size_t)rc * NPROJ + C_XBC + c0)); v.x &= mk; v.y &= mk; v.z &= mk; v.w &= mk; rows[t] = v; }
#pragma unroll
            for (int rr = 0; rr < 16; ++rr) {
                float acc[8];
#pragma unroll
                for (int e = 0; e < 8; ++e) acc[e] = bias[e];
#pragma unroll
                for (int t = 0; t < 5; ++t) {
#pragma unroll
                    for (int e2 = 0; e2 < 4; ++e2) { const unsigned u = rows[rr + t][e2]; acc[2 * e2] += w[t][2 * e2] * bflo(u); acc[2 * e2 + 1] += w[t][2 * e2 + 1] * bfhi(u); } }
                v4u o;
#pragma unroll
                for (int e2 = 0; e2 < 4; ++e2) o[e2] = pk2(acc[2 * e2] * __builtin_amdgcn_rcpf(1.f + __expf(-acc[2 * e2])), acc[2 * e2 + 1] * __builtin_amdgcn_rcpf(1.f + __expf(-acc[2 * e2 + 1])));
                *(v4u*)(XBC2 + (size_t)(row0 + rr) * XBW + c0) = o;
            }
        }
    }
    {
        const float* dtb = A.in[16] + layer * 12; const float* alog = A.in[17] + layer * 12;
        for (int it = gt; it < nrows * 12; it += NGT) {
            const int row = rowbase + it / 12, j = it % 12;
            const float xv = bf1(PROJ[(size_t)row * NPROJ + C_DT + j]) + dtb[j];
            const float dt = xv > 20.f ? xv : log1pf(expf(xv));
            DTLA[(size_t)row * 24 + j] = dt; DTLA[(size_t)row * 24 + 12 + j] = -dt * expf(alog[j]);
        }
    }
}
constexpr int AT_KSTR = 144, AT_VSTR = 192, AT_TK = 128, AT_KBYTES = AT_TK * AT_KSTR, AT_VBYTES = AT_TK * AT_VSTR;
constexpr float AT_THR = 6.0f;
__device__ __forceinline__ void attn_unit(LAS unsigned char* lds, const bf16* PROJ, bf16* MIXA, const float* qn, const float* kn, int b, int hq, int qrow0, int kt0, int nkt, int tid, int lane, int wave) {
    const int g = hq / 3, r32 = lane & 31, hi = lane >> 5;
    const GAS bf16* PROJg = (const GAS bf16*)PROJ; GAS bf16* MIXAg = (GAS bf16*)MIXA;
    LAS unsigned char* QP = lds + 2 * AT_KBYTES + 2 * AT_VBYTES + wave * 4096 + lane * 16;
    bf16x8 qf_in[4];
    { const GAS bf16* qp = PROJg + (size_t)(qrow0 + wave * 32 + r32) * NPROJ + C_QA + hq * 64 + hi * 8;
#pragma unroll
      for (int d0 = 0; d0 < 4; ++d0) qf_in[d0] = *(const GAS bf16x8*)(qp + d0 * 16); }
    const int lkey = tid >> 3, lch = tid & 7;
    const GAS bf16* kcol = PROJg + C_KA + g * 64 + lch * 8; const GAS bf16* vcol = PROJg + C_VA + g * 64 + lch * 8;
    LAS unsigned char* KB = lds; LAS unsigned char* VB = lds + 2 * AT_KBYTES;
    const int kwoff = lkey * AT_KSTR + lch * 16, vwoff = lkey * AT_VSTR + lch * 16;
    const int kroff = r32 * AT_KSTR + hi * 16;
    const int vroff = (4 * hi + ((lane & 15) >> 2)) * AT_VSTR + (((lane >> 4) & 1) * 16 + (lane & 3) * 4) * 2;
    float m = 0.f, lsum = 0.f; f32x16 o0, o1, negm, zero16;
#pragma unroll
    for (int r = 0; r < 16; ++r) { o0[r] = 0.f; o1[r] = 0.f; negm[r] = 0.f; zero16[r] = 0.f; }
    v4u kreg[2], vreg[2];
#define AT_LOAD(kt) do { _Pragma("unroll") for (int h2 = 0; h2 < 2; ++h2) { const int kk = (kt) * AT_TK + h2 * 64 + lkey; \
        const size_t row = kk < SEQ ? (size_t)b * SEQ + kk : (size_t)MLAT + b * LCTX + (kk - SEQ); kreg[h2] = *(const GAS v4u*)(kcol + row * NPROJ); vreg[h2] = *(const GAS v4u*)(vcol + row * NPROJ); } } while (0)
#define AT_STORE(buf) do { _Pragma("unroll") for (int h2 = 0; h2 < 2; ++h2) { *(LAS v4u*)(KB + (buf) * AT_KBYTES + h2 * 64 * AT_KSTR + kwoff) = kreg[h2]; \
        *(LAS v4u*)(VB + (buf) * AT_VBYTES + h2 * 64 * AT_VSTR + vwoff) = vreg[h2]; } } while (0)
#define AT_QK(P0, P1, Kc, DYN) do { { const bf16x8 a0 = *(const LAS bf16x8*)(Kc), a1 = *(const LAS bf16x8*)((Kc) + 32 * AT_KSTR), q = (DYN) ? *(const LAS bf16x8*)(QP) : qf_in[0]; \
            P0 = MFMA32(a0, q, (DYN) ? negm : zero16); P1 = MFMA32(a1, q, (DYN) ? negm : zero16); } \
        _Pragma("unroll") for (int d0 = 1; d0 < 4; ++d0) { const bf16x8 a0 = *(const LAS bf16x8*)((Kc) + d0 * 32), a1 = *(const LAS bf16x8*)((Kc) + 32 * AT_KSTR + d0 * 32), q = (DYN) ? *(const LAS bf16x8*)(QP + d0 * 1024) : qf_in[d0]; \
            P0 = MFMA32(a0, q, P0); P1 = MFMA32(a1, q, P1); } } while (0)
#define AT_STEP(C0, C1, N0, N1, Kn, Vc, HASN, DYN) do { if (DYN) { \
        float mxa = max3f(C0[0], C0[1], C1[0]), mxb = max3f(C0[2], C0[3], C1[1]); mxa = max3f(mxa, C1[2], C1[3]); \
        _Pragma("unroll") for (int r = 4; r < 16; r += 4) { mxa = max3f(mxa, C0[r], C0[r + 1]); mxb = max3f(mxb, C0[r + 2], C0[r + 3]); mxa = max3f(mxa, C1[r], C1[r + 1]); mxb = max3f(mxb, C1[r + 2], C1[r + 3]); } \
        float mx = max3f(mxa, mxb, mxb); mx = max3f(mx, __shfl_xor(mx, 32), mx); \
        if (first || __any(mx > AT_THR)) { const float dl = first ? mx : fmaxf(mx, 0.f); m += dl; const float alpha = __builtin_amdgcn_exp2f(-dl); \
            _Pragma("unroll") for (int r = 0; r < 16; ++r) { C0[r] -= dl; C1[r] -= dl; o0[r] *= alpha; o1[r] *= alpha; negm[r] = -m; } \
            lsum *= alpha; first = false; } } \
        if (HASN) AT_QK(N0, N1, Kn, DYN); \
        float rs = 0.f; \
        _Pragma("unroll") for (int r = 0; r < 16; ++r) { C0[r] = __builtin_amdgcn_exp2f(C0[r]); C1[r] = __builtin_amdgcn_exp2f(C1[r]); rs += C0[r] + C1[r]; } \
        lsum += rs; \
        bf16x8 pf[4]; \
        _Pragma("unroll") for (int s = 0; s < 4; ++s) { v4u w; \
            _Pragma("unroll") for (int e = 0; e < 4; ++e) { const int r = 8 * (s & 1) + 2 * e; w[e] = (s < 2) ? pk2(C0[r], C0[r + 1]) : pk2(C1[r], C1[r + 1]); } \
            pf[s] = __builtin_bit_cast(bf16x8, w); } \
        _Pragma("unroll") for (int s = 0; s < 4; ++s) { \
            const s16x4 a_lo = tr16((Vc) + (16 * s) * AT_VSTR), a_hi = tr16((Vc) + (16 * s + 8) * AT_VSTR); \
            const s16x4 b_lo = tr16((Vc) + (16 * s) * AT_VSTR + 64), b_hi = tr16((Vc) + (16 * s + 8) * AT_VSTR + 64); \
            o0 = MFMA32(CAT8(a_lo, a_hi), pf[s], o0); o1 = MFMA32(CAT8(b_lo, b_hi), pf[s], o1); } } while (0)
#define AT_FENCE __builtin_amdgcn_sched_barrier(0)
#define AT_E(C, r) do { C[r] = __builtin_amdgcn_exp2f(C[r]); C[(r) + 1] = __builtin_amdgcn_exp2f(C[(r) + 1]); } while (0)
#define AT_A(C, r, W) do { rs += C[r]; rs2 += C[(r) + 1]; W = pk2(C[r], C[(r) + 1]); } while (0)
#define AT_VRD(V, s) do { V[0] = tr16((Vc_) + (16 * (s)) * AT_VSTR); V[1] = tr16((Vc_) + (16 * (s) + 8) * AT_VSTR); V[2] = tr16((Vc_) + (16 * (s)) * AT_VSTR + 64); V[3] = tr16((Vc_) + (16 * (s) + 8) * AT_VSTR + 64); } while (0)
#define AT_STEP_S(C0, C1, N0, N1, Kn, Vc, HASN) do { \
        const LAS unsigned char* Vc_ = (Vc); bf16x8 ka[4], kb[4]; s16x4 va[4], vb[4]; v4u w0, w1, w2, w3; float rs = 0.f, rs2 = 0.f; \
        if (HASN) { _Pragma("unroll") for (int d0 = 0; d0 < 4; ++d0) { ka[d0] = *(const LAS bf16x8*)((Kn) + d0 * 32); kb[d0] = *(const LAS bf16x8*)((Kn) + 32 * AT_KSTR + d0 * 32); } } \
        AT_FENCE; AT_E(C0, 0); \
        AT_FENCE; AT_VRD(va, 0); AT_E(C0, 2); AT_A(C0, 0, w0[0]); \
        AT_FENCE; if (HASN) N0 = MFMA32(ka[0], qf_in[0], zero16); AT_E(C0, 4); AT_A(C0, 2, w0[1]); \
        AT_FENCE; if (HASN) N1 = MFMA32(kb[0], qf_in[0], zero16); AT_E(C0, 6); AT_A(C0, 4, w0[2]); \
        AT_FENCE; if (HASN) N0 = MFMA32(ka[1], qf_in[1], N0); AT_E(C0, 8); AT_A(C0, 6, w0[3]); \
        AT_FENCE; if (HASN) N1 = MFMA32(kb[1], qf_in[1], N1); AT_VRD(vb, 1); AT_E(C0, 10); AT_A(C0, 8, w1[0]); \
        AT_FENCE; o0 = MFMA32(CAT8(va[0], va[1]), __builtin_bit_cast(bf16x8, w0), o0); AT_E(C0, 12); AT_A(C0, 10, w1[1]); \
        AT_FENCE; o1 = MFMA32(CAT8(va[2], va[3]), __builtin_bit_cast(bf16x8, w0), o1); AT_E(C0, 14); AT_A(C0, 12, w1[2]); \
        AT_FENCE; if (HASN) N0 = MFMA32(ka[2], qf_in[2], N0); AT_E(C1, 0); AT_A(C0, 14, w1[3]); \
        AT_FENCE; if (HASN) N1 = MFMA32(kb[2], qf_in[2], N1); AT_VRD(va, 2); AT_E(C1, 2); AT_A(C1, 0, w2[0]); \
        AT_FENCE; o0 = MFMA32(CAT8(vb[0], vb[1]), __builtin_bit_cast(bf16x8, w1), o0); AT_E(C1, 4); AT_A(C1, 2, w2[1]); \
        AT_FENCE; o1 = MFMA32(CAT8(vb[2], vb[3]), __builtin_bit_cast(bf16x8, w1), o1); AT_E(C1, 6); AT_A(C1, 4, w2[2]); \
        AT_FENCE; if (HASN) N0 = MFMA32(ka[3], qf_in[3], N0); AT_E(C1, 8); AT_A(C1, 6, w2[3]); \
        AT_FENCE; if (HASN) N1 = MFMA32(kb[3], qf_in[3], N1); AT_VRD(vb, 3); AT_E(C1, 10); AT_A(C1, 8, w3[0]); \
        AT_FENCE; o0 = MFMA32(CAT8(va[0], va[1]), __builtin_bit_cast(bf16x8, w2), o0); AT_E(C1, 12); AT_A(C1, 10, w3[1]); \
        AT_FENCE; o1 = MFMA32(CAT8(va[2], va[3]), __builtin_bit_cast(bf16x8, w2), o1); AT_E(C1, 14); AT_A(C1, 12, w3[2]); \
        AT_FENCE; AT_A(C1, 14, w3[3]); o0 = MFMA32(CAT8(vb[0], vb[1]), __builtin_bit_cast(bf16x8, w3), o0); o1 = MFMA32(CAT8(vb[2], vb[3]), __builtin_bit_cast(bf16x8, w3), o1); lsum += rs + rs2; \
        AT_FENCE; } while (0)
    AT_LOAD(kt0);
    __syncthreads();
#pragma unroll
    for (int d0 = 0; d0 < 4; ++d0) *(LAS bf16x8*)(QP + d0 * 1024) = qf_in[d0];
    AT_STORE(0);
    if (nkt > 1) AT_LOAD(kt0 + 1);
    __syncthreads();
    bool first = true;
    f32x16 pA0, pA1, pB0, pB1;
    float Mb;
    { float gq = fabsf(((const GAS float*)qn)[lane]), gk = fabsf(((const GAS float*)kn)[lane]);
#pragma unroll
      for (int o = 1; o < 64; o <<= 1) { gq = fmaxf(gq, __shfl_xor(gq, o)); gk = fmaxf(gk, __shfl_xor(gk, o)); }
      Mb = 8.25f * LOG2E * gq * gk; }
#define AT_LOOP(DYN) do { \
    AT_QK(pA0, pA1, KB + kroff, DYN); \
    for (int t = 0; t < nkt; ++t) { \
        const int cur = t & 1; \
        if (t + 1 < nkt) AT_STORE(cur ^ 1); \
        if (t + 2 < nkt) AT_LOAD(kt0 + t + 2); \
        const LAS unsigned char* Kc = KB + cur * AT_KBYTES + kroff; const LAS unsigned char* Vc = VB + cur * AT_VBYTES + vroff; \
        AT_STEP(pA0, pA1, pB0, pB1, Kc + 64 * AT_KSTR, Vc, true, DYN); \
        __syncthreads(); \
        const LAS unsigned char* Kn = KB + (cur ^ 1) * AT_KBYTES + kroff; \
        AT_STEP(pB0, pB1, pA0, pA1, Kn, Vc + 64 * AT_VSTR, (t + 1 < nkt), DYN); \
        __syncthreads(); \
    } } while (0)
#define AT_LOOP_S() do { \
    AT_QK(pA0, pA1, KB + kroff, 0); \
    for (int t = 0; t < nkt; ++t) { \
        const int cur = t & 1; \
        if (t + 1 < nkt) AT_STORE(cur ^ 1); \
        if (t + 2 < nkt) AT_LOAD(kt0 + t + 2); \
        const LAS unsigned char* Kc = KB + cur * AT_KBYTES + kroff; const LAS unsigned char* Vc = VB + cur * AT_VBYTES + vroff; \
        AT_STEP_S(pA0, pA1, pB0, pB1, Kc + 64 * AT_KSTR, Vc, true); \
        __syncthreads(); \
        const LAS unsigned char* Kn = KB + (cur ^ 1) * AT_KBYTES + kroff; \
        AT_STEP_S(pB0, pB1, pA0, pA1, Kn, Vc + 64 * AT_VSTR, (t + 1 < nkt)); \
        __syncthreads(); \
    } } while (0)
    if (Mb < 60.f) AT_LOOP_S();
    else AT_LOOP(1);
#undef AT_LOOP
#undef AT_LOOP_S
#undef AT_STEP_S
#undef AT_E
#undef AT_A
#undef AT_VRD
#undef AT_FENCE
#undef AT_QK
#undef AT_STEP
#undef AT_LOAD
#undef AT_STORE
    lsum += __shfl_xor(lsum, 32);
    const float inv = 1.f / lsum;
    GAS bf16* op = MIXAg + (size_t)(qrow0 + wave * 32 + r32) * DM + hq * 64 + 8 * hi;
#pragma unroll
    for (int p = 0; p < 2; ++p) {
#pragma unroll
        for (int h2 = 0; h2 < 2; ++h2) {
            const int ga = 8 * p, gb = 8 * p + 4;
            unsigned ax, ay, bx, by;
            if (h2 == 0) { ax = pk2(o0[ga] * inv, o0[ga + 1] * inv); ay = pk2(o0[ga + 2] * inv, o0[ga + 3] * inv); bx = pk2(o0[gb] * inv, o0[gb + 1] * inv); by = pk2(o0[gb + 2] * inv, o0[gb + 3] * inv); }
            else         { ax = pk2(o1[ga] * inv, o1[ga + 1] * inv); ay = pk2(o1[ga + 2] * inv, o1[ga + 3] * inv); bx = pk2(o1[gb] * inv, o1[gb + 1] * inv); by = pk2(o1[gb + 2] * inv, o1[gb + 3] * inv); }
            const auto r0 = __builtin_amdgcn_permlane32_swap(ax, bx, false, false); const auto r1 = __builtin_amdgcn_permlane32_swap(ay, by, false, false);
            v4u w; w.x = r0[0]; w.y = r1[0]; w.z = r0[1]; w.w = r1[1];
            *(GAS v4u*)(op + 32 * h2 + 16 * p) = w;
        }
    }
}
template <int N>
__device__ __forceinline__ void rec_unit(LAS unsigned char* lds, int tid, int lane, int wave,
                                         const bf16* Qg, const bf16* Kg, const bf16* Vg, int pitch,
                                         const float* dtla, int dt_off, int la_off, float la_const,
                                         bf16* Yg, int ypitch, int b, bool rev, bool ctx_out) {
    constexpr int QSTR = N * 2 + 16, VSTR = 144;
    constexpr int KB_ = 128 * QSTR, VB_ = 128 * VSTR, SB_ = 64 * QSTR, FB_ = 2560;
    constexpr int OFF_K = 0, OFF_V = 2 * KB_, OFF_S = OFF_V + 2 * VB_, OFF_F = OFF_S + 2 * SB_;
    static_assert(OFF_F + 2 * FB_ <= LDSCTL_OFF, "rec_unit LDS map");
    constexpr int NT = N / 16, KS = N / 32, TPW = NT / 2, CPR = N / 8, NLD = CPR / 4;
    const int c = lane & 15, quad = lane >> 4, q4 = c >> 2, p4 = c & 3;
    const GAS bf16* Qgg = (const GAS bf16*)Qg; const GAS bf16* Kgg = (const GAS bf16*)Kg; const GAS bf16* Vgg = (const GAS bf16*)Vg; const GAS float* dtg = (const GAS float*)dtla; GAS bf16* Ygg = (GAS bf16*)Yg;
    const int own_nt = wave % NT, own_pt0 = (wave / NT) * TPW;
    const int itile = wave < 4 ? wave : 11 - wave;
    const int icol = 16 * itile + c;
    f32x4 sacc[TPW];
#pragma unroll
    for (int i = 0; i < TPW; ++i) sacc[i] = (f32x4){0.f, 0.f, 0.f, 0.f};
    v4u rk[NLD], rv[2]; bf16x8 qn[KS]; float la0 = la_const, la1 = la_const, s0 = 1.f, s1 = 1.f;
#define RC_GEOM(ci_) const bool isctx_ = (ci_) < 2; const int cc_ = isctx_ ? (ci_) : (ci_) - 2; const int sbase_ = isctx_ ? MLAT + b * LCTX : b * SEQ, slen_ = isctx_ ? LCTX : SEQ; \
        const int pos0_ = rev ? (slen_ - 1 - cc_ * 128) : cc_ * 128, pstep_ = rev ? -1 : 1;
#define RC_LOAD(ci_) do { RC_GEOM(ci_) \
        _Pragma("unroll") for (int k = 0; k < NLD; ++k) { const int idx = tid + k * 512, ip = idx / CPR, ch = idx % CPR; const size_t row = (size_t)(sbase_ + pos0_ + pstep_ * ip); \
            rk[k] = *(const GAS v4u*)(Kgg + row * pitch + ch * 8); } \
        _Pragma("unroll") for (int k = 0; k < 2; ++k) { const int idx = tid + k * 512, ip = idx >> 3, ch = idx & 7; const size_t row = (size_t)(sbase_ + pos0_ + pstep_ * ip); \
            rv[k] = *(const GAS v4u*)(Vgg + row * pitch + ch * 8); } \
        { const GAS bf16* qp = Qgg + (size_t)(sbase_ + pos0_ + pstep_ * icol) * pitch + quad * 8; \
          _Pragma("unroll") for (int ks = 0; ks < KS; ++ks) qn[ks] = *(const GAS bf16x8*)(qp + ks * 32); } \
        if (wave == 0 && dtla) { const size_t r0 = (size_t)(sbase_ + pos0_ + pstep_ * (2 * lane)), r1 = (size_t)(sbase_ + pos0_ + pstep_ * (2 * lane + 1)); \
            la0 = dtg[r0 * 24 + la_off]; la1 = dtg[r1 * 24 + la_off]; s0 = dtg[r0 * 24 + dt_off]; s1 = dtg[r1 * 24 + dt_off]; } } while (0)
#define RC_STORE(bf_) do { \
        _Pragma("unroll") for (int k = 0; k < NLD; ++k) { const int idx = tid + k * 512, ip = idx / CPR, ch = idx % CPR; *(LAS v4u*)(lds + OFF_K + (bf_) * KB_ + ip * QSTR + ch * 16) = rk[k]; } \
        _Pragma("unroll") for (int k = 0; k < 2; ++k) { const int idx = tid + k * 512, ip = idx >> 3, ch = idx & 7; *(LAS v4u*)(lds + OFF_V + (bf_) * VB_ + ip * VSTR + ch * 16) = rv[k]; } } while (0)
#define RC_CUM(bf_) do { if (wave == 0) { LAS float* CUMw = (LAS float*)(lds + OFF_F + (bf_) * FB_); \
            const float pair = la0 + la1; float v = pair; \
            _Pragma("unroll") for (int o = 1; o < 64; o <<= 1) { const float t = __shfl_up(v, o); if (lane >= o) v += t; } \
            const float c1 = v, c0 = (v - pair) + la0, last = __shfl(v, 63); \
            CUMw[2 * lane] = c0 * LOG2E; CUMw[2 * lane + 1] = c1 * LOG2E; \
            CUMw[128 + 2 * lane] = __expf(c0); CUMw[128 + 2 * lane + 1] = __expf(c1); \
            CUMw[256 + 2 * lane] = s0 * __expf(last - c0); CUMw[256 + 2 * lane + 1] = s1 * __expf(last - c1); \
            CUMw[384 + 2 * lane] = s0; CUMw[384 + 2 * lane + 1] = s1; \
            if (lane == 0) CUMw[512] = __expf(last); } } while (0)
    RC_LOAD(0);
    __syncthreads();
    for (int i = tid; i < SB_ / 4; i += NWAVES * 64) ((LAS unsigned*)(lds + OFF_S))[i] = 0u;
    RC_STORE(0); RC_CUM(0);
    bf16x8 qf[KS];
#pragma unroll
    for (int ks = 0; ks < KS; ++ks) qf[ks] = qn[ks];
    RC_LOAD(1);
    __syncthreads();
    for (int ci = 0; ci < 18; ++ci) {
        RC_GEOM(ci)
        const int cur = ci & 1;
        const LAS unsigned char* Kc = lds + OFF_K + cur * KB_; const LAS unsigned char* Vc = lds + OFF_V + cur * VB_; const LAS unsigned char* Sc = lds + OFF_S + cur * SB_;
        const LAS float* CUM = (const LAS float*)(lds + OFF_F + cur * FB_); const LAS float* ECUM = CUM + 128; const LAS float* WJ = CUM + 256; const LAS float* SJ = CUM + 384;
        const float cum_i = CUM[icol], ecum_i = ECUM[icol];
        const bool want_y = !isctx_ || ctx_out;
        if (want_y) {
            f32x4 ya[4];
            {   bf16x8 sf[4][KS];
#pragma unroll
                for (int pt = 0; pt < 4; ++pt)
#pragma unroll
                    for (int ks = 0; ks < KS; ++ks) sf[pt][ks] = *(const LAS bf16x8*)(Sc + (16 * pt + c) * QSTR + ks * 64 + quad * 16);
#pragma unroll
                for (int pt = 0; pt < 4; ++pt) ya[pt] = (f32x4){0.f, 0.f, 0.f, 0.f};
#pragma unroll
                for (int ks = 0; ks < KS; ++ks)
#pragma unroll
                    for (int pt = 0; pt < 4; ++pt) ya[pt] = MFMA16(sf[pt][ks], qf[ks], ya[pt]);
#pragma unroll
                for (int pt = 0; pt < 4; ++pt) ya[pt] = ya[pt] * ecum_i; }
            const int nkk = (itile >> 1) + 1;
#define RC_YSTEPS(NKK) do { \
            _Pragma("unroll") for (int kk = 0; kk < (NKK); ++kk) { \
                bf16x8 ka[2][KS]; \
                _Pragma("unroll") for (int half = 0; half < 2; ++half) \
                    _Pragma("unroll") for (int ks = 0; ks < KS; ++ks) ka[half][ks] = *(const LAS bf16x8*)(Kc + (32 * kk + 16 * half + c) * QSTR + ks * 64 + quad * 16); \
                f32x4 cj[2], sj[2]; \
                _Pragma("unroll") for (int half = 0; half < 2; ++half) { cj[half] = *(const LAS f32x4*)(CUM + 32 * kk + 16 * half + 4 * quad); sj[half] = *(const LAS f32x4*)(SJ + 32 * kk + 16 * half + 4 * quad); } \
                s16x4 vlo[4], vhi[4]; \
                _Pragma("unroll") for (int pt = 0; pt < 4; ++pt) { const LAS unsigned char* vp = Vc + (32 * kk + 4 * quad + q4) * VSTR + (16 * pt + 4 * p4) * 2; vlo[pt] = tr16(vp); vhi[pt] = tr16(vp + 16 * VSTR); } \
                f32x4 g0 = (f32x4){0.f, 0.f, 0.f, 0.f}, g1 = (f32x4){0.f, 0.f, 0.f, 0.f}; \
                _Pragma("unroll") for (int ks = 0; ks < KS; ++ks) { g0 = MFMA16(ka[0][ks], qf[ks], g0); g1 = MFMA16(ka[1][ks], qf[ks], g1); } \
                v4u w; \
                _Pragma("unroll") for (int half = 0; half < 2; ++half) { const f32x4 gacc = half ? g1 : g0; float pv[4]; \
                    _Pragma("unroll") for (int r = 0; r < 4; ++r) { const int j = 32 * kk + 16 * half + 4 * quad + r; const bool ok = rev ? (j < icol) : (j <= icol); \
                        const float e = __builtin_amdgcn_exp2f(fminf(cum_i - cj[half][r], 0.f)); pv[r] = ok ? gacc[r] * sj[half][r] * e : 0.f; } \
                    w[2 * half] = pk2(pv[0], pv[1]); w[2 * half + 1] = pk2(pv[2], pv[3]); } \
                const bf16x8 pfr = __builtin_bit_cast(bf16x8, w); \
                _Pragma("unroll") for (int pt = 0; pt < 4; ++pt) ya[pt] = MFMA16(CAT8(vlo[pt], vhi[pt]), pfr, ya[pt]); \
            } } while (0)
            if (nkk == 4) RC_YSTEPS(4); else if (nkk == 3) RC_YSTEPS(3); else if (nkk == 2) RC_YSTEPS(2); else RC_YSTEPS(1);
#undef RC_YSTEPS
            GAS bf16* yp = Ygg + (size_t)(sbase_ + pos0_ + pstep_ * icol) * ypitch + 4 * quad;
#pragma unroll
            for (int pt = 0; pt < 4; ++pt) { v2u w; w.x = pk2(ya[pt][0], ya[pt][1]); w.y = pk2(ya[pt][2], ya[pt][3]); *(GAS v2u*)(yp + 16 * pt) = w; }
        }
        if (ci + 1 < 18) { RC_STORE(cur ^ 1); RC_CUM(cur ^ 1);
#pragma unroll
            for (int ks = 0; ks < KS; ++ks) qf[ks] = qn[ks];
            if (ci + 2 < 18) RC_LOAD(ci + 2); }
        { const float dec = CUM[512];
#pragma unroll
          for (int i = 0; i < TPW; ++i) sacc[i] = sacc[i] * dec;
#pragma unroll
          for (int kk = 0; kk < 4; ++kk) {
              const LAS unsigned char* kp = Kc + (32 * kk + 8 * quad + q4) * QSTR + (16 * own_nt + 4 * p4) * 2;
              const s16x4 klo = tr16(kp), khi = tr16(kp + 4 * QSTR);
              const f32x4 w0 = *(const LAS f32x4*)(WJ + 32 * kk + 8 * quad), w1 = *(const LAS f32x4*)(WJ + 32 * kk + 8 * quad + 4);
              v4u kw; kw.x = pk2(bf1((bf16)klo[0]) * w0[0], bf1((bf16)klo[1]) * w0[1]); kw.y = pk2(bf1((bf16)klo[2]) * w0[2], bf1((bf16)klo[3]) * w0[3]);
              kw.z = pk2(bf1((bf16)khi[0]) * w1[0], bf1((bf16)khi[1]) * w1[1]); kw.w = pk2(bf1((bf16)khi[2]) * w1[2], bf1((bf16)khi[3]) * w1[3]);
              const bf16x8 kb = __builtin_bit_cast(bf16x8, kw);
#pragma unroll
              for (int i = 0; i < TPW; ++i) { const LAS unsigned char* vp = Vc + (32 * kk + 8 * quad + q4) * VSTR + (16 * (own_pt0 + i) + 4 * p4) * 2;
                  const s16x4 lo = tr16(vp), hi = tr16(vp + 4 * VSTR); sacc[i] = MFMA16(CAT8(lo, hi), kb, sacc[i]); }
          } }
#pragma unroll
        for (int i = 0; i < TPW; ++i)
#pragma unroll
            for (int r = 0; r < 4; ++r) *(LAS bf16*)(lds + OFF_S + (cur ^ 1) * SB_ + (16 * (own_pt0 + i) + 4 * quad + r) * QSTR + (16 * own_nt + c) * 2) = (bf16)f2bf(sacc[i][r]);
        __syncthreads();
    }
#undef RC_GEOM
#undef RC_LOAD
#undef RC_STORE
#undef RC_CUM
}
__device__ __forceinline__ void finish_rows(const Args& A, unsigned char* ws, int layer, int m0, int m1, int mstep, int lane) {
    const bf16* PROJ = (const bf16*)(ws + WS_BIG); const bf16* XBC2 = (const bf16*)(ws + WS_XBC2);
    bf16* MIXA = (bf16*)(ws + WS_XN);
    const int Mrows = layer == 0 ? MALL : MLAT;
    const bf16* Yret = (const bf16*)A.out; const bf16* Yssd = Yret + (size_t)2 * Mrows * 256;
    const f32x4 gg = *(const f32x4*)(A.in[12] + layer * 256 + 4 * lane), gb = *(const f32x4*)(A.in[13] + layer * 256 + 4 * lane);
    const int l8 = lane < 48 ? lane : 0;
    const float dsk = A.in[18][layer * 6 + (l8 >> 3)];
    const f32x4 ng0 = *(const f32x4*)(A.in[19] + layer * 384 + 8 * l8), ng1 = *(const f32x4*)(A.in[19] + layer * 384 + 8 * l8 + 4);
#pragma unroll 2
    for (int m = m0; m < m1; m += mstep) {
        {
            const v2u a = __builtin_nontemporal_load((const v2u*)(Yret + (size_t)m * 256 + 4 * lane)), bq = __builtin_nontemporal_load((const v2u*)(Yret + ((size_t)Mrows + m) * 256 + 4 * lane));
            const v2u gq = __builtin_nontemporal_load((const v2u*)(PROJ + (size_t)m * NPROJ + C_GR + 4 * lane));
            float y[4] = {bflo(a.x) + bflo(bq.x), bfhi(a.x) + bfhi(bq.x), bflo(a.y) + bflo(bq.y), bfhi(a.y) + bfhi(bq.y)};
            const float gv[4] = {bflo(gq.x), bfhi(gq.x), bflo(gq.y), bfhi(gq.y)};
            const float mu = sum16((y[0] + y[1]) + (y[2] + y[3])) * (1.f / 64.f);
            float d[4], q = 0.f;
#pragma unroll
            for (int e = 0; e < 4; ++e) { d[e] = y[e] - mu; q += d[e] * d[e]; }
            const float rstd = rsqrtf(sum16(q) * (1.f / 64.f) + EPS);
            float o[4];
#pragma unroll
            for (int e = 0; e < 4; ++e) o[e] = (d[e] * rstd * gg[e] + gb[e]) * silu_f(gv[e]);
            v2u w; w.x = pk2(o[0], o[1]); w.y = pk2(o[2], o[3]); *(v2u*)(MIXA + (size_t)m * DM + 384 + 4 * lane) = w;
        }
        {
            float u[8]; float ss = 0.f;
            if (lane < 48) {
                const v4u a = __builtin_nontemporal_load((const v4u*)(Yssd + (size_t)m * 384 + 8 * lane)), bq = __builtin_nontemporal_load((const v4u*)(Yssd + ((size_t)Mrows + m) * 384 + 8 * lane));
                const v4u xs = __builtin_nontemporal_load((const v4u*)(XBC2 + (size_t)m * XBW + 8 * lane)), z = __builtin_nontemporal_load((const v4u*)(PROJ + (size_t)m * NPROJ + C_Z + 8 * lane));
#pragma unroll
                for (int e2 = 0; e2 < 4; ++e2) { const float y0 = bflo(a[e2]) + bflo(bq[e2]) + dsk * bflo(xs[e2]), y1 = bfhi(a[e2]) + bfhi(bq[e2]) + dsk * bfhi(xs[e2]);
                    u[2 * e2] = y0 * silu_f(bflo(z[e2])); u[2 * e2 + 1] = y1 * silu_f(bfhi(z[e2])); ss += u[2 * e2] * u[2 * e2] + u[2 * e2 + 1] * u[2 * e2 + 1]; }
            } else {
#pragma unroll
                for (int e = 0; e < 8; ++e) u[e] = 0.f;
            }
            const float rstd = rsqrtf(wave_sum(ss) * (1.f / 384.f) + EPS);
            if (lane < 48) { v4u w; w.x = pk2(u[0] * rstd * ng0[0], u[1] * rstd * ng0[1]); w.y = pk2(u[2] * rstd * ng0[2], u[3] * rstd * ng0[3]);
                w.z = pk2(u[4] * rstd * ng1[0], u[5] * rstd * ng1[1]); w.w = pk2(u[6] * rstd * ng1[2], u[7] * rstd * ng1[3]);
                *(v4u*)(MIXA + (size_t)m * DM + 640 + 8 * lane) = w; }
        }
    }
}

constexpr int U_SSD = 96, U_RET = 64, U_ATT = 384, U_CATT = 48, FIN_ROWS = 32;
__device__ __forceinline__ void mixer_phase(Frame& F, const Args& A, int layer, int rep) {
    const bool ctx_out = layer == 0; const int Mrows = ctx_out ? MALL : MLAT;
    const int n_mix = U_SSD + U_RET + U_ATT + (ctx_out ? U_CATT : 0), total = n_mix + Mrows / FIN_ROWS;
    gu32* recdone = F.ctl + CW_FLAGS + 64 * 8 * (layer + 2 * rep);
    gu32* qword = F.ctl + CW_QUEUE + 64 * layer + 128 * rep;
    for (;;) {
        if (F.tid == 0) F.MISC[16] = __hip_atomic_fetch_add(qword, 1u, RLX_AGENT);
        __syncthreads();
        const int uq = (int)F.MISC[16];
        __syncthreads();
#ifdef REP_ONLY_REC
        if (rep > 0 && (uq >= U_SSD + U_RET && uq < n_mix)) continue;
#endif
#ifdef REP_ONLY_ATT
        if (rep > 0 && (uq < U_SSD + U_RET || uq >= n_mix)) continue;
#endif
        if (uq >= total) break;
        int tid = F.tid; asm volatile("" : "+v"(tid));
        const int lane = tid & 63, wave = __builtin_amdgcn_readfirstlane(tid >> 6);
        unsigned char* wsb = A.ws; asm volatile("" : "+s"(wsb));
        const int u = uq;
        const bf16* PROJ = (const bf16*)(wsb + WS_BIG); const bf16* XBC2 = (const bf16*)(wsb + WS_XBC2); const float* DTLA = (const float*)(wsb + WS_DTLA);
        bf16* MIXA = (bf16*)(wsb + WS_XN);
        bf16* Yret = (bf16*)A.out; bf16* Yssd = Yret + (size_t)2 * Mrows * 256;
#define REC_PUBLISH(b_) do { asm volatile("s_waitcnt vmcnt(0)" ::: "memory"); __syncthreads(); \
            if (tid == 0) { __builtin_amdgcn_fence(__ATOMIC_RELEASE, "agent"); asm volatile("s_waitcnt vmcnt(0)" ::: "memory"); __hip_atomic_fetch_add(recdone + 64 * (b_), 1u, RLX_AGENT); } } while (0)
        if (u >= n_mix) {
            const int row0 = (u - n_mix) * FIN_ROWS, b = row0 < MLAT ? row0 >> 11 : (row0 - MLAT) >> 8;
            if (tid == 0) { unsigned sp = 0; while (__hip_atomic_load(recdone + 64 * b, RLX_AGENT) < 20u && ++sp < (1u << 24)) __builtin_amdgcn_s_sleep(4);
                __builtin_amdgcn_fence(__ATOMIC_ACQUIRE, "agent"); asm volatile("s_waitcnt vmcnt(0)" ::: "memory"); }
            __syncthreads();
            finish_rows(A, wsb, layer, row0 + wave, row0 + FIN_ROWS, NWAVES, lane);
            continue;
        }
        if (u < U_SSD) {
            const int b = u / 12, h = (u % 12) >> 1, dir = u & 1, g = h / 3;
            rec_unit<128>(F.lds, tid, lane, wave, XBC2 + 640 + g * 128, XBC2 + 384 + g * 128, XBC2 + h * 64, XBW,
                          DTLA, dir * 6 + h, 12 + dir * 6 + h, 0.f, Yssd + (size_t)dir * Mrows * 384 + h * 64, 384, b, dir == 1, ctx_out);
            REC_PUBLISH(b);
        } else if (u < U_SSD + U_RET) {
            const int v = u - U_SSD, b = v >> 3, h = (v & 7) >> 1, dir = v & 1;
            const float dl = A.in[11][layer * 8 + dir * 4 + h];
            const float lg = fminf(dl, 0.f) - log1pf(expf(-fabsf(dl)));
            rec_unit<64>(F.lds, tid, lane, wave, PROJ + C_QR + h * 64, PROJ + C_KR + h * 64, PROJ + C_VR + h * 64, NPROJ,
                         nullptr, 0, 0, lg, Yret + (size_t)dir * Mrows * 256 + h * 64, 256, b, dir == 1, ctx_out);
            REC_PUBLISH(b);
        } else {
            const int v = u - U_SSD - U_RET; const bool isc = v >= U_ATT; const int vc = v - U_ATT;
            const int b = isc ? vc / 6 : v / 48, hq = isc ? vc % 6 : (v % 48) >> 3, qb = v & 7;
            attn_unit(F.lds, PROJ, MIXA, A.in[9] + layer * 64, A.in[10] + layer * 64, b, hq, isc ? MLAT + b * LCTX : b * SEQ + qb * 256, isc ? 16 : 0, isc ? 2 : 18, tid, lane, wave);
        }
    }
}
#ifndef PH_MASK
#define PH_MASK 0xFFFFF
#endif
#define IN(k) (((PH_MASK >> ((k) > 9 ? (k) - 9 : (k))) & 1) && lo <= (k) && (k) < hi)
#ifndef REP_X
#define REP_X 0
#endif
#ifndef REP_GSEL
#define REP_GSEL 0
#endif
#define MKFRAME() Frame F; { int t_ = threadIdx.x; asm volatile("" : "+v"(t_)); F.tid = t_; F.lane = t_ & 63; F.wave = __builtin_amdgcn_readfirstlane(t_ >> 6); F.lds = ldsb; \
    F.MISC = (volatile LAS unsigned*)(ldsb + MISC_OFF); F.ctl = (gu32*)(args.ws + WS_CTL); F.G = gridDim.x; const int bx_ = blockIdx.x; F.vcu = (F.G % 8 == 0) ? (bx_ % 8) * (F.G / 8) + bx_ / 8 : bx_; }
#define SEAM(k) do { if (IN((k) + 1)) xcd_barrier(bar); } while (0)
#define NG (args.in[6] + (size_t)layer * 4 * DM)
#define MODL (MOD + (size_t)layer * 9 * 6144)
#define MOD ((float*)(args.ws + WS_MOD))
#define XN ((bf16*)(args.ws + WS_XN))
#define BIG ((bf16*)(args.ws + WS_BIG))
#define XC ((float*)(args.ws + WS_XC))
#define Win_t ((const bf16*)(args.ws + WS_WIN))
#define Wout_t ((const bf16*)(args.ws + WS_WOUT))
#define W1_t ((const bf16*)(args.ws + WS_W1))
#define W2_t ((const bf16*)(args.ws + WS_W2))
#define SLAB ((bf16*)args.out)
#define XB ((bf16*)(args.ws + WS_XB))
template <int layer>
__device__ __forceinline__ void layer_body(LAS unsigned char* ldsb, const Args& args, const XcdBarrier& bar, const int lo, const int hi) {
        const int pb = 1 + 9 * layer; const int Mrows = layer == 0 ? MALL : MLAT;

        if (IN(pb + 0)) { MKFRAME();
            RowPass P;
            if (layer == 0) P = RowPass{args.in[0], args.in[2], nullptr, nullptr, nullptr, XN, nullptr, nullptr, NG, MODL + 1024, MODL, MALL, nullptr};
            else { P = RowPass{XB, XC, XN, XB, nullptr, XN, MOD + 5120, args.in[6] + 3 * DM, NG, MODL + 1024, MODL, MALL, SLAB}; }
            row_pass<layer, 1, true>(F, P);
#if (REP_X & 2)
            if (layer == 0) { xcd_barrier(bar); row_pass<layer, 1, true>(F, P); }
#endif
            SEAM(pb + 0);
        }
        if (IN(pb + 1)) { MKFRAME();
            pg8::Gemm g{XN, Win_t, MALL, NPROJ, DM, DM}; pg8::StaticOrder S; S.init(MALL, NPROJ, F.G, (int)blockIdx.x, DM / 64);
            fill_rope_table(F);
            EpiProj E{BIG, args.in[9] + layer * 64, args.in[10] + layer * 64, (const LAS float*)(F.lds + ROPE_LDS_OFF)};
            pg8::gemm_phase<EpiProj, pg8::StaticOrder, true, true>(F.lds + RING_OFF, g, S, E);
#if (REP_GSEL & 1)
            xcd_barrier(bar); pg8::gemm_phase<EpiProj, pg8::StaticOrder, true, true>(F.lds + RING_OFF, g, S, E);
#endif
            convert_weights(F, args, layer, 1);
            SEAM(pb + 1);
        }
        if (IN(pb + 2)) { MKFRAME(); prep_rows(args, args.ws, layer, 0, MALL, F.vcu * (NWAVES * 64) + F.tid, F.G * NWAVES * 64);
#if (REP_X & 16)
            xcd_barrier(bar); prep_rows(args, args.ws, layer, 0, MALL, F.vcu * (NWAVES * 64) + F.tid, F.G * NWAVES * 64);
#endif
            SEAM(pb + 2); }
        if (IN(pb + 3)) { MKFRAME(); mixer_phase(F, args, layer, 0);
#ifdef REP_D
            for (int rep = 1; rep <= REP_D; ++rep) { xcd_barrier(bar); mixer_phase(F, args, layer, rep); }
#endif
            if (IN(pb + 5)) xcd_barrier(bar); }
        if (IN(pb + 5)) { MKFRAME();
            pg8::Gemm g{XN, Wout_t, Mrows, DM, DM, DM}; pg8::StaticOrder S; S.init(MLAT, DM, F.G, (int)blockIdx.x, DM / 64);
            pg8::EpiStore<0> E{BIG, DM, SLAB, (size_t)MCTX * DM, MLAT};
            if constexpr (layer == 0) {
                pg8::SplitKOrder K; K.init(MLAT / 256, MCTX / 256, DM / 256, 8, DM / 8, F.G, (int)blockIdx.x); pg8::ComboOrder C; C.init(S, K);
                pg8::gemm_phase<pg8::EpiStore<0>, pg8::ComboOrder, true, true>(F.lds + RING_OFF, g, C, E);
            } else pg8::gemm_phase<pg8::EpiStore<0>, pg8::StaticOrder, true, true>(F.lds + RING_OFF, g, S, E);
#if (REP_GSEL & 2)
            xcd_barrier(bar); if constexpr (layer == 0) {
                pg8::SplitKOrder K; K.init(MLAT / 256, MCTX / 256, DM / 256, 8, DM / 8, F.G, (int)blockIdx.x); pg8::ComboOrder C; C.init(S, K);
                pg8::gemm_phase<pg8::EpiStore<0>, pg8::ComboOrder, true, true>(F.lds + RING_OFF, g, C, E);
            } else pg8::gemm_phase<pg8::EpiStore<0>, pg8::StaticOrder, true, true>(F.lds + RING_OFF, g, S, E);
#endif
            SEAM(pb + 5);
        }
        if (IN(pb + 6)) { MKFRAME();
            RowPass P{layer == 0 ? (const void*)args.in[0] : (const void*)XB, layer == 0 ? args.in[2] : XC, BIG, XB, layer == 0 ? XC : nullptr, XN, MODL + 2048, NG + DM, NG + 2 * DM, MODL + 4096, MODL + 3072, Mrows, layer == 0 ? SLAB : nullptr};
            row_pass<layer, 1>(F, P);
#if (REP_X & 8)
            if (layer == 0) { xcd_barrier(bar); row_pass<layer, 1>(F, P); }
#endif
            SEAM(pb + 6);
        }
        if (IN(pb + 7)) { MKFRAME();
            pg8::Gemm g{XN, W1_t, Mrows, DFF, DM, DM}; pg8::StaticOrder S; S.init(Mrows, DFF, F.G, (int)blockIdx.x, DM / 64);
            pg8::EpiStore<2> E{BIG, DFF, nullptr, 0, 0};
            pg8::gemm_phase<pg8::EpiStore<2>, pg8::StaticOrder, true, true>(F.lds + RING_OFF, g, S, E);
            if constexpr (layer == 0) convert_weights(F, args, 1, 2);
#if (REP_GSEL & 4)
            xcd_barrier(bar); pg8::gemm_phase<pg8::EpiStore<2>, pg8::StaticOrder, true, true>(F.lds + RING_OFF, g, S, E);
#endif
            SEAM(pb + 7);
        }
        if (IN(pb + 8)) { MKFRAME();
            pg8::Gemm g{BIG, W2_t, Mrows, DM, DFF, DFF}; pg8::StaticOrder S; S.init(MLAT, DM, F.G, (int)blockIdx.x, DFF / 64);
            pg8::EpiStore<0> E{XN, DM, SLAB, (size_t)MCTX * DM, MLAT};
            if constexpr (layer == 0) {
                pg8::SplitKOrder K; K.init(MLAT / 256, MCTX / 256, DM / 256, 8, DFF / 8, F.G, (int)blockIdx.x); pg8::ComboOrder C; C.init(S, K);
                pg8::gemm_phase<pg8::EpiStore<0>, pg8::ComboOrder, true, true>(F.lds + RING_OFF, g, C, E);
            } else pg8::gemm_phase<pg8::EpiStore<0>, pg8::StaticOrder, true, true>(F.lds + RING_OFF, g, S, E);
#if (REP_GSEL & 8)
            xcd_barrier(bar); if constexpr (layer == 0) {
                pg8::SplitKOrder K; K.init(MLAT / 256, MCTX / 256, DM / 256, 8, DFF / 8, F.G, (int)blockIdx.x); pg8::ComboOrder C; C.init(S, K);
                pg8::gemm_phase<pg8::EpiStore<0>, pg8::ComboOrder, true, true>(F.lds + RING_OFF, g, C, E);
            } else pg8::gemm_phase<pg8::EpiStore<0>, pg8::StaticOrder, true, true>(F.lds + RING_OFF, g, S, E);
#endif
            SEAM(pb + 8);
        }
    }
__global__ void __launch_bounds__(NWAVES * 64, 2) fwd_kernel(Args args) {
    extern __shared__ __attribute__((aligned(16))) unsigned char lds[];
    LAS unsigned char* ldsb = (LAS unsigned char*)lds;
    for (int u = threadIdx.x; u < (LDS_BYTES - LDSCTL_OFF) / 4; u += NWAVES * 64) ((LAS unsigned*)(ldsb + LDSCTL_OFF))[u] = 0u;
    __syncthreads();
    XcdBarrier bar; bar.bar = (unsigned*)((gu32*)(args.ws + WS_CTL) + CW_BAR); bar.x = 0; bar.st = nullptr;
    if (!MK_PER_PHASE) bar = xcd_barrier_post((unsigned*)((gu32*)(args.ws + WS_CTL) + CW_BAR), (volatile LAS unsigned*)(ldsb + MISC_OFF) + 8);
    const int lo = args.ph_lo, hi = args.ph_hi;

    if (IN(0)) { MKFRAME(); mod_phase(F, args); convert_weights(F, args, 0, 0);
        SEAM(0); }
    layer_body<0>(ldsb, args, bar, lo, hi);
    layer_body<1>(ldsb, args, bar, lo, hi);
#ifdef REP_BAR
    for (int rb = 0; rb < REP_BAR; ++rb) xcd_barrier(bar);
#endif
    if (IN(19)) { MKFRAME();
        RowPass P{XB, XC, XN, args.out, nullptr, nullptr, MOD + 9 * 6144 + 5120, args.in[6] + 7 * DM, nullptr, nullptr, nullptr, MLAT, nullptr};
        row_pass<1, 0>(F, P);
    }
}

extern "C" void kernel_launch(void* const* d_in, const int* in_sizes, int n_in, void* d_out, int out_size, void* d_ws, size_t ws_size, hipStream_t stream) {
    static int grid = 0;
    if (grid == 0) {
        if (n_in != 22 || in_sizes[0] != MLAT * DM || out_size != MLAT * DM || ws_size < WS_END) {
            fprintf(stderr, "kernel_launch: unexpected shapes: n_in %d in0 %d out %d ws %zu; nothing launched\n", n_in, n_in > 0 ? in_sizes[0] : -1, out_size, ws_size); grid = -1; return; }
        int dev = 0, cus = 0, per_cu = 0;
        if (hipGetDevice(&dev) != hipSuccess || hipDeviceGetAttribute(&cus, hipDeviceAttributeMultiprocessorCount, dev) != hipSuccess) { grid = -1; return; }
        if (hipFuncSetAttribute((const void*)fwd_kernel, hipFuncAttributeMaxDynamicSharedMemorySize, LDS_BYTES) != hipSuccess) { fprintf(stderr, "kernel_launch: hipFuncSetAttribute failed\n"); grid = -1; return; }
        if (hipOccupancyMaxActiveBlocksPerMultiprocessor(&per_cu, (const void*)fwd_kernel, NWAVES * 64, LDS_BYTES) != hipSuccess || per_cu < 1)
            fprintf(stderr, "kernel_launch: note: occupancy query reports %d workgroups per CU\n", per_cu);
        (void)hipGetLastError();
        grid = cus;
    }
    if (grid < 0) return;
    if (hipMemsetAsync((char*)d_ws + WS_CTL, 0, CTL_ZERO_BYTES, stream) != hipSuccess) { fprintf(stderr, "kernel_launch: memset failed\n"); return; }
    Args a{};
    for (int i = 0; i < 22; ++i) a.in[i] = (const float*)d_in[i];
    a.out = (float*)d_out; a.ws = (unsigned char*)d_ws;
#if MK_PER_PHASE
    for (int ph = 0; ph < N_PHASES; ++ph) { a.ph_lo = ph; a.ph_hi = ph + 1; a.li = ph;
        hipLaunchKernelGGL(fwd_kernel, dim3(grid), dim3(NWAVES * 64), LDS_BYTES, stream, a); }
#else
    a.ph_lo = 0; a.ph_hi = N_PHASES; a.li = 0;
    hipLaunchKernelGGL(fwd_kernel, dim3(grid), dim3(NWAVES * 64), LDS_BYTES, stream, a);
#endif
    const hipError_t le = hipPeekAtLastError();
    if (le != hipSuccess) fprintf(stderr, "kernel_launch: launch failed: %s\n", hipGetErrorName(le));
}
```

Baseline: 1.297 ms.

## Replace grid-wide phase barriers with per-XCD batch-local counters and dataflow waits

Introduces a batch-mode schedule that maps each batch's rows to one XCD class and swaps several global xcd_barrier seams for per-class completion counters (GEMMDONE, HDONE, FDONE, IDONE), so later phases start once their own slice is ready. It also adds a separate buffer for the layer-1 input-projection weights so that conversion can move earlier, uses sc1 write-through stores and agent-scope loads so cross-CU visibility holds without full fences, vectorises the dt prep, and changes the split-K factor. The aim is to cut barrier stalls and load imbalance between phases. The costs are much more complex synchronisation, possible deadlock or visibility bugs, and a dependence on grid size being a multiple of 8.

```diff
diff --git a/kernel.hip b/kernel.hip
--- a/kernel.hip
+++ b/kernel.hip
@@ -21,10 +21,14 @@
 struct Gemm { const bf16_t* A; const bf16_t* Bt; int M, N, K, ld; };
 
 struct StaticOrder {
-    int nM, nN, nwg, G, c, nkt;
-    __host__ __device__ void init(int M, int N, int G_, int c_, int nkt_) { nM = M / BM; nN = N / BM; nwg = nM * nN; G = G_; c = c_; nkt = nkt_; }
+    int nM, nN, nwg, G, c, nkt, bmode;
+    __host__ __device__ void init(int M, int N, int G_, int c_, int nkt_) { nM = M / BM; nN = N / BM; nwg = nM * nN; G = G_; c = c_; nkt = nkt_; bmode = 0; }
     __host__ __device__ bool next(int i, Unit& u) const {
         const long L = (long)i * G + c; if (L >= nwg) return false;
+        if (bmode) { const int x = (int)(L % NXCD), l = (int)(L / NXCD), per = nM / NXCD, nig = WGM * nN, fm = (l / nig) * WGM, gsz = (per - fm) < WGM ? (per - fm) : WGM;
+            const int j = fm + (l % nig) % gsz; u.pn = (l % nig) / gsz;
+            if (bmode == 1 && nN == 12 && fm == 0) u.pn = (u.pn + 8) % 12;
+            u.pm = bmode == 1 ? (j < per - 1 ? (per - 1) * x + j : (nM - NXCD) + x) : per * x + j; u.ko = 0; u.ks = -1; u.nkt = nkt; return true; }
         int wgid = (int)L; { const int q = nwg / NXCD, r = nwg % NXCD, xcd = wgid % NXCD, off = wgid / NXCD; wgid = (xcd < r ? xcd * (q + 1) : r * (q + 1) + (xcd - r) * q) + off; }
         const int nig = WGM * nN, gid = wgid / nig, fm = gid * WGM, gsz = (nM - fm) < WGM ? (nM - fm) : WGM;
         u.pm = fm + ((wgid % nig) % gsz); u.pn = (wgid % nig) / gsz; u.ko = 0; u.ks = -1; u.nkt = nkt; return true;
@@ -214,7 +218,9 @@
 constexpr size_t WS_DTLA = 202 * MiB;
 constexpr size_t WS_XC = 206 * MiB;
 constexpr size_t WS_XB = 214 * MiB;
+constexpr size_t WS_WIN1 = 246 * MiB;
 constexpr size_t WS_END = 256 * MiB;
+static_assert(WS_XB + (size_t)MLAT * DM * 2 <= WS_WIN1 && WS_WIN1 + (size_t)NPROJ * DM * 2 <= WS_END, "ws map 3");
 static_assert(WS_BIG + (size_t)MALL * NPROJ * 2 <= WS_XBC2 && WS_XBC2 + (size_t)MALL * XBW * 2 <= WS_DTLA && WS_DTLA + (size_t)MALL * 24 * 4 <= WS_XC, "ws map 1");
 static_assert(WS_BIG + (size_t)MALL * DFF * 2 <= WS_XC && WS_XB + (size_t)MLAT * DM * 2 <= WS_END && WS_XN + (size_t)MALL * DM * 2 <= WS_BIG, "ws map 2");
 constexpr int CW_TMO = 0, CW_CODE = 1, CW_BAR = 4096, CW_QUEUE = 16384, CW_FLAGS = 20480;
@@ -254,6 +260,8 @@
 }
 typedef short v4i16_t __attribute__((ext_vector_type(4)));
 __device__ __forceinline__ s16x4 tr16(const LAS unsigned char* p) { return __builtin_bit_cast(s16x4, __builtin_amdgcn_ds_read_tr16_b64_v4i16((LAS v4i16_t*)p)); }
+__device__ __forceinline__ void st16_wt(const void* p, v4u v) { asm volatile("global_store_dwordx4 %0, %1, off sc1\n\ts_nop 1" :: "v"(p), "v"(v) : "memory"); }
+__device__ __forceinline__ void st8_wt(const void* p, v2u v) { asm volatile("global_store_dwordx2 %0, %1, off sc1\n\ts_nop 0" :: "v"(p), "v"(v) : "memory"); }
 __device__ __forceinline__ float max3f(float a, float b, float c) { float r; asm("v_max3_f32 %0, %1, %2, %3" : "=v"(r) : "v"(a), "v"(b), "v"(c)); return r; }
 #define CAT8(lo, hi) __builtin_shufflevector(lo, hi, 0, 1, 2, 3, 4, 5, 6, 7)
 #define MFMA16(a, b, c) __builtin_amdgcn_mfma_f32_16x16x32_bf16((a), (b), (c), 0, 0, 0)
@@ -298,7 +306,7 @@
     nloc = mine > 0u ? mine : 1u; nx = cnt > 0u ? cnt : 1u;
 }
 
-__device__ __forceinline__ void xcd_barrier(const XcdBarrier& b) {
+__device__ __forceinline__ void xcd_barrier(const XcdBarrier& b, const bool light = false) {
     asm volatile("s_waitcnt vmcnt(0)" ::: "memory");
     __syncthreads();
     if (threadIdx.x == 0) {
@@ -309,7 +317,7 @@
         const unsigned old = xb_add(&bar[XB_XSUB(b.x)], 1u);
         const unsigned gen = old / nloc;
         if (old + 1u == (gen + 1u) * nloc) {
-            __builtin_amdgcn_fence(__ATOMIC_RELEASE, "agent");
+            if (!light) __builtin_amdgcn_fence(__ATOMIC_RELEASE, "agent");
             asm volatile("s_waitcnt vmcnt(0)" ::: "memory");
             const unsigned og = xb_add(&bar[XB_TOP], 1u);
             const unsigned tg = og / nx;
@@ -367,8 +375,9 @@
     constexpr int I_IN = (DM / 64) * (NPROJ / 32), I_OUT = (DM / 64) * (DM / 32), I_1 = (DM / 64) * (DFF / 32), I_2 = (DFF / 64) * (DM / 32);
     if (part == 0) { for (int it = gw; it < I_IN; it += NGW) transpose_item(Win, DM, DIN, NPROJ / 32, Win_t, scr, it, F.lane, true); return; }
     if (part == 2) {
-        const int h0 = (MALL / 256) * (DFF / 256) - 4 * F.G; const int w0 = (h0 > 0 && h0 < F.G) ? h0 : 0; if ((int)blockIdx.x < w0) return;
-        for (int it = ((int)blockIdx.x - w0) * NWAVES + F.wave; it < I_IN; it += (F.G - w0) * NWAVES) transpose_item(Win, DM, DIN, NPROJ / 32, Win_t, scr, it, F.lane, true);
+        const int h0 = (MALL / 256) * (NPROJ / 256) - 3 * F.G; const int w0 = (h0 > 0 && h0 < F.G) ? h0 : 0; if ((int)blockIdx.x < w0) return;
+        bf16* Win1_t = (bf16*)(A.ws + WS_WIN1);
+        for (int it = ((int)blockIdx.x - w0) * NWAVES + F.wave; it < I_IN; it += (F.G - w0) * NWAVES) transpose_item(Win, DM, DIN, NPROJ / 32, Win1_t, scr, it, F.lane, true);
         return; }
     const int idle0 = (MALL / 256) * (NPROJ / 256) - 3 * F.G;
     const int w0 = (idle0 > 0 && idle0 < F.G) ? idle0 : 0; if ((int)blockIdx.x < w0) return;
@@ -394,13 +403,13 @@
         float acc[9];
 #pragma unroll
         for (int r = 0; r < 9; ++r) acc[r] = 0.f;
-        for (int kk0 = 0; kk0 < 128; kk0 += 32) { float wv[32];
-#pragma unroll
-            for (int j = 0; j < 32; ++j) wv[j] = __builtin_nontemporal_load((const GAS float*)W + (size_t)(F.wave * 128 + kk0 + j) * 6144);
-#pragma unroll
-            for (int j = 0; j < 32; ++j) { const int k = F.wave * 128 + kk0 + j;
-#pragma unroll
-                for (int r = 0; r < 9; ++r) acc[r] += sact[r * 1024 + k] * wv[j]; } }
+        for (int kk0 = 0; kk0 < 128; kk0 += 43) { float wv[43];
+#pragma unroll
+            for (int j = 0; j < 43; ++j) { const int kr = kk0 + j < 128 ? kk0 + j : 127; wv[j] = __builtin_nontemporal_load((const GAS float*)W + (size_t)(F.wave * 128 + kr) * 6144); }
+#pragma unroll
+            for (int j = 0; j < 43; ++j) { const int k = F.wave * 128 + (kk0 + j < 128 ? kk0 + j : 127); const float wj = kk0 + j < 128 ? wv[j] : 0.f;
+#pragma unroll
+                for (int r = 0; r < 9; ++r) acc[r] += sact[r * 1024 + k] * wj; } }
 #pragma unroll
         for (int r = 0; r < 9; ++r) red[(F.wave * 9 + r) * 64 + F.lane] = acc[r];
         __syncthreads();
@@ -413,12 +422,13 @@
     __syncthreads();
 }
 
+__device__ __forceinline__ v2u ld8_sc1(const v2u* p) { const unsigned long long x = __hip_atomic_load((const GAS unsigned long long*)p, __ATOMIC_RELAXED, __HIP_MEMORY_SCOPE_AGENT); v2u r; r.x = (unsigned)x; r.y = (unsigned)(x >> 32); return r; }
 struct RowPass {
     const void* xs_lat; const float* xs_ctx; const bf16* o; void* xd_lat; float* xd_ctx; bf16* xn;
     const float* gate; const float* ngo; const float* ngx; const float* scale; const float* shift; int M; const bf16* oslab;
 };
 __device__ __forceinline__ f32x4 bf4(v2u w) { return (f32x4){bflo(w.x), bfhi(w.x), bflo(w.y), bfhi(w.y)}; }
-template <int NR, int XS, int XD>
+template <int NR, int XS, int XD, int NSLAB = 8>
 __device__ __forceinline__ void row_pass_rows(const RowPass& P, const int (&mr)[NR], int lane) {
     f32x4 v[NR][4], ov[NR][4]; int mrow[NR]; bool lat[NR];
 #pragma unroll
@@ -435,18 +445,18 @@
             if (!lat[q] && P.oslab) {
 #pragma unroll
                 for (int j = 0; j < 4; ++j) ov[q][j] = (f32x4){0.f, 0.f, 0.f, 0.f};
-                v2u sw[8][4];
-#pragma unroll
-                for (int ks = 0; ks < 8; ++ks) { const v2u* orow = (const v2u*)(P.oslab + ((size_t)ks * MCTX + (m - MLAT)) * DM);
-#pragma unroll
-                    for (int j = 0; j < 4; ++j) sw[ks][j] = __builtin_nontemporal_load(orow + lane + 64 * j); }
-#pragma unroll
-                for (int ks = 0; ks < 8; ++ks)
+                v2u sw[NSLAB][4];
+#pragma unroll
+                for (int ks = 0; ks < NSLAB; ++ks) { const v2u* orow = (const v2u*)(P.oslab + ((size_t)ks * MCTX + (m - MLAT)) * DM);
+#pragma unroll
+                    for (int j = 0; j < 4; ++j) sw[ks][j] = ld8_sc1(orow + lane + 64 * j); }
+#pragma unroll
+                for (int ks = 0; ks < NSLAB; ++ks)
 #pragma unroll
                     for (int j = 0; j < 4; ++j) ov[q][j] = ov[q][j] + bf4(sw[ks][j]);
             } else { const v2u* orow = (const v2u*)(P.o + (size_t)m * DM);
 #pragma unroll
-                for (int j = 0; j < 4; ++j) { const v2u w = __builtin_nontemporal_load(orow + lane + 64 * j); ov[q][j] = bf4(w); } } }
+                for (int j = 0; j < 4; ++j) { const v2u w = ld8_sc1(orow + lane + 64 * j); ov[q][j] = bf4(w); } } }
         float ss[NR];
 #pragma unroll
         for (int q = 0; q < NR; ++q) { ss[q] = 0.f;
@@ -509,7 +519,7 @@
             for (int j = 0; j < 4; ++j) R.x[q][j] = __builtin_nontemporal_load((const f32x4*)xr + lane + 64 * j); }
         if (P.o) { const v2u* orow = (const v2u*)(P.o + (size_t)mr[q] * DM);
 #pragma unroll
-            for (int j = 0; j < 4; ++j) R.o[q][j] = __builtin_nontemporal_load(orow + lane + 64 * j); } }
+            for (int j = 0; j < 4; ++j) R.o[q][j] = ld8_sc1(orow + lane + 64 * j); } }
 }
 template <int XS, int XD>
 __device__ __forceinline__ void row_raw_compute(const RowPass& P, const RowRaw<XS>& R, int m0, int m1, int lane) {
@@ -591,11 +601,12 @@
             const f32x4 y = ((v[j] * rstd) * n4) * (sc + 1.f) + sh; v2u w; w.x = pk2(y.x, y.y); w.y = pk2(y.z, y.w); xo[lane + 64 * j] = w; }
     }
 }
-template <int XS, int XD, bool QUAD = (XS == 1)>
-__device__ __forceinline__ void row_pass(Frame& F, const RowPass& P) {
-    const int gw = F.vcu * NWAVES + F.wave, NGW = F.G * NWAVES, lane = F.lane;
-    const int Ml = P.M < MLAT ? P.M : MLAT;
-    int m = gw;
+struct RowRange { int m0, stride, mlend, mc0, mcend; };
+template <int XS, int XD, bool QUAD = (XS == 1), int NSLAB = 8>
+__device__ __forceinline__ void row_pass(Frame& F, const RowPass& P, const RowRange R) {
+    const int NGW = R.stride, lane = F.lane;
+    const int Ml = R.mlend;
+    int m = R.m0;
     if constexpr (QUAD) {
         if (m + 3 * NGW < Ml) {
             RowRaw<XS> c0, c1; row_raw_load<XS>(P, c0, m, m + NGW, lane); row_raw_load<XS>(P, c1, m + 2 * NGW, m + 3 * NGW, lane);
@@ -623,7 +634,8 @@
             cur = nxt;
         }
     }
-    for (; m < P.M; m += NGW) { const int mr[1] = {m}; row_pass_rows<1, XS, XD>(P, mr, lane); }
+    for (; m < Ml; m += NGW) { const int mr[1] = {m}; row_pass_rows<1, XS, XD, NSLAB>(P, mr, lane); }
+    for (int mc = R.mc0; mc < R.mcend; mc += NGW) { const int mr[1] = {mc}; row_pass_rows<1, XS, XD, NSLAB>(P, mr, lane); }
 }
 
 constexpr int ROPE_LDS_OFF = 131072;
@@ -647,7 +659,7 @@
                     for (int bj = 0; bj < 2; ++bj) { const int pos = u.pn * 256 + bj * 128 + wc * 32 + 8 * fq; const int col = pos < 1152 ? pos - 512 : pos;
                         const pg8::f32x4 v0 = acc[ai][bj][m][0], v1 = acc[ai][bj][m][1];
                         v4u w; w.x = pk2(v0[0], v0[1]); w.y = pk2(v0[2], v0[3]); w.z = pk2(v1[0], v1[1]); w.w = pk2(v1[2], v1[3]);
-                        *(v4u*)(rowp + col) = w; } }
+                        st16_wt(rowp + col, w); } }
             return;
         }
         const int pn = u.pn; const bool att = pn < 2, iskatt = (pn == 1) && (wc >= 2), lat = u.pm < MLAT / 256;
@@ -689,17 +701,17 @@
                 bf16* rowp = O + (size_t)r * NPROJ + hb + 8 * fq;
 #pragma unroll
                 for (int bj = 0; bj < 2; ++bj) { v4u w; w.x = pk2(x[bj][0] * scl, x[bj][1] * scl); w.y = pk2(x[bj][2] * scl, x[bj][3] * scl); w.z = pk2(x[bj][4] * scl, x[bj][5] * scl); w.w = pk2(x[bj][6] * scl, x[bj][7] * scl);
-                    *(v4u*)(rowp + 32 * bj) = w; }
+                    st16_wt(rowp + 32 * bj, w); }
             }
     }
 };
-__device__ __forceinline__ void prep_rows(const Args& A, unsigned char* ws, int layer, int rowbase, int nrows, int gt, int NGT) {
+__device__ __forceinline__ void prep_rows(const Args& A, unsigned char* ws, int layer, int rowbase, int nrows, int rowbase2, int nrows2, int gt, int NGT) {
     bf16* PROJ = (bf16*)(ws + WS_BIG); bf16* XBC2 = (bf16*)(ws + WS_XBC2); float* DTLA = (float*)(ws + WS_DTLA);
     {
         const float* cw = A.in[14] + (size_t)layer * 5 * XBW; const float* cb = A.in[15] + (size_t)layer * XBW;
-        constexpr int NCH = XBW / 8; const int NIT = (nrows / 16) * NCH;
+        constexpr int NCH = XBW / 8; const int NIT = ((nrows + nrows2) / 16) * NCH;
         for (int it = gt; it < NIT; it += NGT) {
-            const int run = it / NCH, ch = it % NCH, c0 = ch * 8, row0 = rowbase + run * 16;
+            const int run = it / NCH, ch = it % NCH, c0 = ch * 8, row0 = run < nrows / 16 ? rowbase + run * 16 : rowbase2 + (run - nrows / 16) * 16;
             const int sbeg = row0 < MLAT ? (row0 & ~(SEQ - 1)) : MLAT + ((row0 - MLAT) & ~(LCTX - 1));
             const int send = sbeg + (row0 < MLAT ? SEQ : LCTX);
             float w[5][8], bias[8];
@@ -723,17 +735,20 @@
                 v4u o;
 #pragma unroll
                 for (int e2 = 0; e2 < 4; ++e2) o[e2] = pk2(acc[2 * e2] * __builtin_amdgcn_rcpf(1.f + __expf(-acc[2 * e2])), acc[2 * e2 + 1] * __builtin_amdgcn_rcpf(1.f + __expf(-acc[2 * e2 + 1])));
-                *(v4u*)(XBC2 + (size_t)(row0 + rr) * XBW + c0) = o;
+                st16_wt(XBC2 + (size_t)(row0 + rr) * XBW + c0, o);
             }
         }
     }
     {
         const float* dtb = A.in[16] + layer * 12; const float* alog = A.in[17] + layer * 12;
-        for (int it = gt; it < nrows * 12; it += NGT) {
-            const int row = rowbase + it / 12, j = it % 12;
-            const float xv = bf1(PROJ[(size_t)row * NPROJ + C_DT + j]) + dtb[j];
-            const float dt = xv > 20.f ? xv : log1pf(expf(xv));
-            DTLA[(size_t)row * 24 + j] = dt; DTLA[(size_t)row * 24 + 12 + j] = -dt * expf(alog[j]);
+        for (int it = gt; it < (nrows + nrows2) * 3; it += NGT) {
+            const int rq = it / 3, q = it % 3, row = rq < nrows ? rowbase + rq : rowbase2 + (rq - nrows);
+            const v2u raw = __builtin_nontemporal_load((const v2u*)(PROJ + (size_t)row * NPROJ + C_DT + 4 * q));
+            const f32x4 bq = *(const f32x4*)(dtb + 4 * q), aq = *(const f32x4*)(alog + 4 * q);
+            const float xr[4] = {bflo(raw.x), bfhi(raw.x), bflo(raw.y), bfhi(raw.y)}; f32x4 dt4, la4;
+#pragma unroll
+            for (int e = 0; e < 4; ++e) { const float xv = xr[e] + bq[e]; const float dt = xv > 20.f ? xv : log1pf(expf(xv)); dt4[e] = dt; la4[e] = -dt * expf(aq[e]); }
+            st16_wt(DTLA + (size_t)row * 24 + 4 * q, __builtin_bit_cast(v4u, dt4)); st16_wt(DTLA + (size_t)row * 24 + 12 + 4 * q, __builtin_bit_cast(v4u, la4));
         }
     }
 }
@@ -875,7 +890,7 @@
             else         { ax = pk2(o1[ga] * inv, o1[ga + 1] * inv); ay = pk2(o1[ga + 2] * inv, o1[ga + 3] * inv); bx = pk2(o1[gb] * inv, o1[gb + 1] * inv); by = pk2(o1[gb + 2] * inv, o1[gb + 3] * inv); }
             const auto r0 = __builtin_amdgcn_permlane32_swap(ax, bx, false, false); const auto r1 = __builtin_amdgcn_permlane32_swap(ay, by, false, false);
             v4u w; w.x = r0[0]; w.y = r1[0]; w.z = r0[1]; w.w = r1[1];
-            *(GAS v4u*)(op + 32 * h2 + 16 * p) = w;
+            st16_wt((const void*)(op + 32 * h2 + 16 * p), w);
         }
     }
 }
@@ -1032,7 +1047,7 @@
             float o[4];
 #pragma unroll
             for (int e = 0; e < 4; ++e) o[e] = (d[e] * rstd * gg[e] + gb[e]) * silu_f(gv[e]);
-            v2u w; w.x = pk2(o[0], o[1]); w.y = pk2(o[2], o[3]); *(v2u*)(MIXA + (size_t)m * DM + 384 + 4 * lane) = w;
+            v2u w; w.x = pk2(o[0], o[1]); w.y = pk2(o[2], o[3]); st8_wt(MIXA + (size_t)m * DM + 384 + 4 * lane, w);
         }
         {
             float u[8]; float ss = 0.f;
@@ -1049,22 +1064,45 @@
             const float rstd = rsqrtf(wave_sum(ss) * (1.f / 384.f) + EPS);
             if (lane < 48) { v4u w; w.x = pk2(u[0] * rstd * ng0[0], u[1] * rstd * ng0[1]); w.y = pk2(u[2] * rstd * ng0[2], u[3] * rstd * ng0[3]);
                 w.z = pk2(u[4] * rstd * ng1[0], u[5] * rstd * ng1[1]); w.w = pk2(u[6] * rstd * ng1[2], u[7] * rstd * ng1[3]);
-                *(v4u*)(MIXA + (size_t)m * DM + 640 + 8 * lane) = w; }
+                st16_wt(MIXA + (size_t)m * DM + 640 + 8 * lane, w); }
         }
     }
 }
 
 constexpr int U_SSD = 96, U_RET = 64, U_ATT = 384, U_CATT = 48, FIN_ROWS = 32;
-__device__ __forceinline__ void mixer_phase(Frame& F, const Args& A, int layer, int rep) {
+__device__ __forceinline__ void mixer_phase(Frame& F, const Args& A, int layer, int rep, unsigned gmask = 0xffu) {
     const bool ctx_out = layer == 0; const int Mrows = ctx_out ? MALL : MLAT;
     const int n_mix = U_SSD + U_RET + U_ATT + (ctx_out ? U_CATT : 0), total = n_mix + Mrows / FIN_ROWS;
     gu32* recdone = F.ctl + CW_FLAGS + 64 * 8 * (layer + 2 * rep);
-    gu32* qword = F.ctl + CW_QUEUE + 64 * layer + 128 * rep;
+    const int per_q = 12 + 8 + 48 + (ctx_out ? 6 : 0) + 64 + (ctx_out ? 8 : 0);
+    gu32* qhead = F.ctl + CW_QUEUE + 64 * 8 * (layer + 2 * rep);
+#define MIX_LIGHT (F.MISC[40] != 0u)
+#define MIX_HOME ((int)blockIdx.x & 7)
+#define MIX_HOMEFL (F.ctl + CW_FLAGS + 10752 + 64 * 8 * (layer + 2 * rep))
+    int qi = MIX_HOME; bool scan = false; unsigned prep_mask = 0u, acq_mask = 0u;
     for (;;) {
-        if (F.tid == 0) F.MISC[16] = __hip_atomic_fetch_add(qword, 1u, RLX_AGENT);
+        if (F.wave == 0) {
+            int q = qi; bool none = false;
+            if (scan) { const unsigned h = F.lane < 8 ? __hip_atomic_load(qhead + 64 * F.lane, RLX_AGENT) : 0xffffffffu;
+                const unsigned fl = (F.lane < 8 && MIX_LIGHT && (int)F.lane != MIX_HOME) ? __hip_atomic_load(MIX_HOMEFL + 64 * F.lane, RLX_AGENT) : 1u;
+                const unsigned mask = (unsigned)__ballot(F.lane < 8 && h < (unsigned)per_q && fl != 0u) & 0xffu;
+                const unsigned rot = ((mask >> qi) | (mask << (8 - qi))) & 0xffu;
+                if (rot == 0u) none = true; else q = (qi + __builtin_ctz(rot)) & 7; }
+            if (F.lane == 0) { F.MISC[17] = (unsigned)q; F.MISC[16] = none ? 0xffffffffu : __hip_atomic_fetch_add(qhead + 64 * q, 1u, RLX_AGENT); }
+        }
         __syncthreads();
-        const int uq = (int)F.MISC[16];
+        const unsigned idxu = F.MISC[16]; const int qsel = (int)F.MISC[17];
         __syncthreads();
+        if (idxu == 0xffffffffu) break;
+        qi = qsel;
+        if ((int)idxu >= per_q) { scan = true; continue; }
+        int uq;
+        { int k = (int)idxu; const int bq = qi;
+          if (k < 12) uq = bq * 12 + k; else { k -= 12;
+          if (k < 8) uq = U_SSD + bq * 8 + k; else { k -= 8;
+          if (k < 48) uq = U_SSD + U_RET + bq * 48 + k; else { k -= 48;
+          if (ctx_out && k < 6) uq = U_SSD + U_RET + U_ATT + bq * 6 + k; else { if (ctx_out) k -= 6;
+          if (k < 64) uq = n_mix + bq * 64 + k; else uq = n_mix + MLAT / FIN_ROWS + bq * 8 + (k - 64); } } } } }
 #ifdef REP_ONLY_REC
         if (rep > 0 && (uq >= U_SSD + U_RET && uq < n_mix)) continue;
 #endif
@@ -1079,23 +1117,38 @@
         const bf16* PROJ = (const bf16*)(wsb + WS_BIG); const bf16* XBC2 = (const bf16*)(wsb + WS_XBC2); const float* DTLA = (const float*)(wsb + WS_DTLA);
         bf16* MIXA = (bf16*)(wsb + WS_XN);
         bf16* Yret = (bf16*)A.out; bf16* Yssd = Yret + (size_t)2 * Mrows * 256;
+#define MIX_GEMM_WAIT(b_) do { if (!((gmask >> (b_)) & 1u)) { if (tid == 0) { unsigned sp_ = 0; \
+                while (__hip_atomic_load(F.ctl + CW_FLAGS + 3072 + 64 * (8 * layer + (b_)), RLX_AGENT) < (unsigned)((MALL / 256 / 8) * (NPROJ / 256)) && ++sp_ < (1u << 24)) __builtin_amdgcn_s_sleep(2); \
+                __builtin_amdgcn_fence(__ATOMIC_ACQUIRE, "agent"); asm volatile("s_waitcnt vmcnt(0)" ::: "memory"); } __syncthreads(); gmask |= 1u << (b_); } } while (0)
 #define REC_PUBLISH(b_) do { asm volatile("s_waitcnt vmcnt(0)" ::: "memory"); __syncthreads(); \
-            if (tid == 0) { __builtin_amdgcn_fence(__ATOMIC_RELEASE, "agent"); asm volatile("s_waitcnt vmcnt(0)" ::: "memory"); __hip_atomic_fetch_add(recdone + 64 * (b_), 1u, RLX_AGENT); } } while (0)
+            if (tid == 0) { __builtin_amdgcn_fence(__ATOMIC_RELEASE, "agent"); asm volatile("s_waitcnt vmcnt(0)" ::: "memory"); __hip_atomic_fetch_add(recdone + 64 * (b_), 1u, RLX_AGENT); \
+                if (MIX_LIGHT) __hip_atomic_store(MIX_HOMEFL + 64 * MIX_HOME, 1u, RLX_AGENT); } } while (0)
         if (u >= n_mix) {
             const int row0 = (u - n_mix) * FIN_ROWS, b = row0 < MLAT ? row0 >> 11 : (row0 - MLAT) >> 8;
-            if (tid == 0) { unsigned sp = 0; while (__hip_atomic_load(recdone + 64 * b, RLX_AGENT) < 20u && ++sp < (1u << 24)) __builtin_amdgcn_s_sleep(4);
-                __builtin_amdgcn_fence(__ATOMIC_ACQUIRE, "agent"); asm volatile("s_waitcnt vmcnt(0)" ::: "memory"); }
-            __syncthreads();
+            if (!((acq_mask >> b) & 1u)) {
+                if (tid == 0) { unsigned sp = 0; while (__hip_atomic_load(recdone + 64 * b, RLX_AGENT) < 20u && ++sp < (1u << 24)) __builtin_amdgcn_s_sleep(4);
+                    __builtin_amdgcn_fence(__ATOMIC_ACQUIRE, "agent"); asm volatile("s_waitcnt vmcnt(0)" ::: "memory"); }
+                __syncthreads();
+                acq_mask |= 1u << b;
+            }
             finish_rows(A, wsb, layer, row0 + wave, row0 + FIN_ROWS, NWAVES, lane);
             continue;
         }
         if (u < U_SSD) {
             const int b = u / 12, h = (u % 12) >> 1, dir = u & 1, g = h / 3;
+            if (!((prep_mask >> b) & 1u)) {
+                if (tid == 0) { const unsigned need = (unsigned)((F.G - b + 7) >> 3); unsigned sp = 0;
+                    while (__hip_atomic_load(F.ctl + CW_FLAGS + 2048 + 64 * (8 * layer + b), RLX_AGENT) < need && ++sp < (1u << 24)) __builtin_amdgcn_s_sleep(2);
+                    __builtin_amdgcn_fence(__ATOMIC_ACQUIRE, "agent"); asm volatile("s_waitcnt vmcnt(0)" ::: "memory"); }
+                __syncthreads();
+                prep_mask |= 1u << b;
+            }
             rec_unit<128>(F.lds, tid, lane, wave, XBC2 + 640 + g * 128, XBC2 + 384 + g * 128, XBC2 + h * 64, XBW,
                           DTLA, dir * 6 + h, 12 + dir * 6 + h, 0.f, Yssd + (size_t)dir * Mrows * 384 + h * 64, 384, b, dir == 1, ctx_out);
             REC_PUBLISH(b);
         } else if (u < U_SSD + U_RET) {
             const int v = u - U_SSD, b = v >> 3, h = (v & 7) >> 1, dir = v & 1;
+            MIX_GEMM_WAIT(b);
             const float dl = A.in[11][layer * 8 + dir * 4 + h];
             const float lg = fminf(dl, 0.f) - log1pf(expf(-fabsf(dl)));
             rec_unit<64>(F.lds, tid, lane, wave, PROJ + C_QR + h * 64, PROJ + C_KR + h * 64, PROJ + C_VR + h * 64, NPROJ,
@@ -1104,6 +1157,7 @@
         } else {
             const int v = u - U_SSD - U_RET; const bool isc = v >= U_ATT; const int vc = v - U_ATT;
             const int b = isc ? vc / 6 : v / 48, hq = isc ? vc % 6 : (v % 48) >> 3, qb = v & 7;
+            MIX_GEMM_WAIT(b);
             attn_unit(F.lds, PROJ, MIXA, A.in[9] + layer * 64, A.in[10] + layer * 64, b, hq, isc ? MLAT + b * LCTX : b * SEQ + qb * 256, isc ? 16 : 0, isc ? 2 : 18, tid, lane, wave);
         }
     }
@@ -1121,55 +1175,108 @@
 #define MKFRAME() Frame F; { int t_ = threadIdx.x; asm volatile("" : "+v"(t_)); F.tid = t_; F.lane = t_ & 63; F.wave = __builtin_amdgcn_readfirstlane(t_ >> 6); F.lds = ldsb; \
     F.MISC = (volatile LAS unsigned*)(ldsb + MISC_OFF); F.ctl = (gu32*)(args.ws + WS_CTL); F.G = gridDim.x; const int bx_ = blockIdx.x; F.vcu = (F.G % 8 == 0) ? (bx_ % 8) * (F.G / 8) + bx_ / 8 : bx_; }
 #define SEAM(k) do { if (IN((k) + 1)) xcd_barrier(bar); } while (0)
+#define SEAM_LIGHT(k) do { if (IN((k) + 1)) xcd_barrier(bar, F.MISC[40] != 0u); } while (0)
+#define CLSMASK(c_) ((gu32*)(args.ws + WS_CTL) + CW_FLAGS + 10240 + 64 * (c_))
 #define NG (args.in[6] + (size_t)layer * 4 * DM)
 #define MODL (MOD + (size_t)layer * 9 * 6144)
 #define MOD ((float*)(args.ws + WS_MOD))
 #define XN ((bf16*)(args.ws + WS_XN))
 #define BIG ((bf16*)(args.ws + WS_BIG))
 #define XC ((float*)(args.ws + WS_XC))
-#define Win_t ((const bf16*)(args.ws + WS_WIN))
+#define Win_t ((const bf16*)(args.ws + (layer == 0 ? WS_WIN : WS_WIN1)))
 #define Wout_t ((const bf16*)(args.ws + WS_WOUT))
 #define W1_t ((const bf16*)(args.ws + WS_W1))
 #define W2_t ((const bf16*)(args.ws + WS_W2))
 #define SLAB ((bf16*)args.out)
 #define XB ((bf16*)(args.ws + WS_XB))
+namespace pg8 {
+struct HOrder {
+    StaticOrder s; gu32* lat; gu32* ctx; mutable int k;
+    __device__ bool next(int i, Unit& u) const { return s.next(i, u); }
+    __device__ __forceinline__ void a_ready(const Unit&) const {}
+    __device__ __forceinline__ void done(const Unit&) const {
+        ++k; if (k < 4) return;
+        asm volatile("s_waitcnt vmcnt(0)" ::: "memory"); __syncthreads();
+        if (threadIdx.x == 0) { if (k == 4) __hip_atomic_fetch_add(lat, 4u, RLX_AGENT); else __hip_atomic_fetch_add(ctx, 1u, RLX_AGENT); }
+    }
+};
+struct I0Order {
+    StaticOrder s; int x, r, kslice; gu32* ctx; unsigned need; mutable bool ready;
+    __device__ bool next(int i, Unit& u) const {
+        if (i == 0) return s.next(0, u);
+        if (r < 16 || i > 1) return false;
+        const int idx = r - 16; u.pm = s.nM + x; u.pn = idx >> 2; u.ks = idx & 3; u.ko = u.ks * kslice; u.nkt = kslice / BK; return true;
+    }
+    __device__ __forceinline__ void a_ready(const Unit& u) const {
+        if (u.ks < 0 || ready) return;
+        if ((threadIdx.x & 63) == 0) { unsigned sp = 0; while (__hip_atomic_load(ctx, RLX_AGENT) < need && ++sp < (1u << 24)) __builtin_amdgcn_s_sleep(2); }
+        __builtin_amdgcn_fence(__ATOMIC_ACQUIRE, "agent"); asm volatile("s_waitcnt vmcnt(0)" ::: "memory");
+        ready = true;
+    }
+    __device__ __forceinline__ void done(const Unit&) const {}
+};
+}
 template <int layer>
 __device__ __forceinline__ void layer_body(LAS unsigned char* ldsb, const Args& args, const XcdBarrier& bar, const int lo, const int hi) {
         const int pb = 1 + 9 * layer; const int Mrows = layer == 0 ? MALL : MLAT;
 
+        const bool bm = (gridDim.x % 8u) == 0u; unsigned gmask0 = bm ? 0u : 0xffu;
+#define GEMMDONE(b_) (F.ctl + CW_FLAGS + 3072 + 64 * (8 * layer + (b_)))
+#define HDONE(b_) (F.ctl + CW_FLAGS + 4096 + 64 * (8 * layer + (b_)))
+#define HLAT(b_) (F.ctl + CW_FLAGS + 5120 + 64 * (b_))
+#define HCTX(b_) (F.ctl + CW_FLAGS + 5632 + 64 * (b_))
+#define WAIT_CNT(ptr_, need_) do { if (F.tid == 0) { unsigned sp_ = 0; while (__hip_atomic_load((ptr_), RLX_AGENT) < (need_) && ++sp_ < (1u << 24)) __builtin_amdgcn_s_sleep(2); \
+            __builtin_amdgcn_fence(__ATOMIC_ACQUIRE, "agent"); asm volatile("s_waitcnt vmcnt(0)" ::: "memory"); } __syncthreads(); } while (0)
+#define WAIT_CNT_RP(ptr_, need_) do { if (F.tid == 0) { unsigned sp_ = 0; while (__hip_atomic_load((ptr_), RLX_AGENT) < (need_) && ++sp_ < (1u << 24)) __builtin_amdgcn_s_sleep(2); \
+            if (F.MISC[40] == 0u) { __builtin_amdgcn_fence(__ATOMIC_ACQUIRE, "agent"); asm volatile("s_waitcnt vmcnt(0)" ::: "memory"); } } __syncthreads(); } while (0)
+#define FDONE(b_) (F.ctl + CW_FLAGS + 6144 + 64 * (8 * layer + (b_)))
+#define IDONE_L(l_, b_) (F.ctl + CW_FLAGS + 7168 + 64 * (8 * (l_) + (b_)))
+        const int cls = (int)blockIdx.x & 7, pgw = (((int)gridDim.x - cls + 7) >> 3) * NWAVES;
+#define RRANGE(PM_) (bm ? RowRange{SEQ * cls + ((int)blockIdx.x >> 3) * NWAVES + F.wave, pgw, SEQ * cls + SEQ, MLAT + LCTX * cls + ((int)blockIdx.x >> 3) * NWAVES + F.wave, (PM_) > MLAT ? MLAT + LCTX * cls + LCTX : 0} \
+                    : RowRange{F.vcu * NWAVES + F.wave, F.G * NWAVES, (PM_) < MLAT ? (PM_) : MLAT, MLAT + F.vcu * NWAVES + F.wave, (PM_)})
+#define GEMM_UNITS_OF_WG(total_) (((total_) - (int)blockIdx.x + F.G - 1) / F.G)
+#define PUBLISH_CNT(ptr_, n_) do { asm volatile("s_waitcnt vmcnt(0)" ::: "memory"); __syncthreads(); if (F.tid == 0) __hip_atomic_fetch_add((ptr_), (unsigned)(n_), RLX_AGENT); } while (0)
         if (IN(pb + 0)) { MKFRAME();
             RowPass P;
             if (layer == 0) P = RowPass{args.in[0], args.in[2], nullptr, nullptr, nullptr, XN, nullptr, nullptr, NG, MODL + 1024, MODL, MALL, nullptr};
             else { P = RowPass{XB, XC, XN, XB, nullptr, XN, MOD + 5120, args.in[6] + 3 * DM, NG, MODL + 1024, MODL, MALL, SLAB}; }
-            row_pass<layer, 1, true>(F, P);
+            if (layer == 1 && bm) WAIT_CNT_RP(IDONE_L(0, cls), 64u);
+            row_pass<layer, 1, true, 4>(F, P, RRANGE(MALL));
 #if (REP_X & 2)
-            if (layer == 0) { xcd_barrier(bar); row_pass<layer, 1, true>(F, P); }
-#endif
-            SEAM(pb + 0);
+            if (layer == 0) { xcd_barrier(bar); row_pass<layer, 1, true>(F, P, RRANGE(MALL)); }
+#endif
+            SEAM_LIGHT(pb + 0);
         }
         if (IN(pb + 1)) { MKFRAME();
-            pg8::Gemm g{XN, Win_t, MALL, NPROJ, DM, DM}; pg8::StaticOrder S; S.init(MALL, NPROJ, F.G, (int)blockIdx.x, DM / 64);
+            pg8::Gemm g{XN, Win_t, MALL, NPROJ, DM, DM}; pg8::StaticOrder S; S.init(MALL, NPROJ, F.G, (int)blockIdx.x, DM / 64); S.bmode = bm ? 1 : 0;
             fill_rope_table(F);
             EpiProj E{BIG, args.in[9] + layer * 64, args.in[10] + layer * 64, (const LAS float*)(F.lds + ROPE_LDS_OFF)};
             pg8::gemm_phase<EpiProj, pg8::StaticOrder, true, true>(F.lds + RING_OFF, g, S, E);
 #if (REP_GSEL & 1)
             xcd_barrier(bar); pg8::gemm_phase<EpiProj, pg8::StaticOrder, true, true>(F.lds + RING_OFF, g, S, E);
 #endif
+            if (bm) {
+                asm volatile("s_waitcnt vmcnt(0)" ::: "memory"); __syncthreads();
+                if (F.tid == 0) { const int nun = ((MALL / 256) * (NPROJ / 256) - (int)blockIdx.x + F.G - 1) / F.G; __hip_atomic_fetch_add(GEMMDONE((int)blockIdx.x & 7), (unsigned)nun, RLX_AGENT); }
+            }
             convert_weights(F, args, layer, 1);
-            SEAM(pb + 1);
-        }
-        if (IN(pb + 2)) { MKFRAME(); prep_rows(args, args.ws, layer, 0, MALL, F.vcu * (NWAVES * 64) + F.tid, F.G * NWAVES * 64);
-#if (REP_X & 16)
-            xcd_barrier(bar); prep_rows(args, args.ws, layer, 0, MALL, F.vcu * (NWAVES * 64) + F.tid, F.G * NWAVES * 64);
-#endif
-            SEAM(pb + 2); }
-        if (IN(pb + 3)) { MKFRAME(); mixer_phase(F, args, layer, 0);
+            if constexpr (layer == 0) convert_weights(F, args, 1, 2);
+            if (!bm) SEAM(pb + 1);
+        }
+        if (IN(pb + 2)) { MKFRAME();
+            const int pbat = (int)blockIdx.x & 7, prank = (int)blockIdx.x >> 3, pgrp = (F.G - pbat + 7) >> 3;
+            if (bm) { WAIT_CNT(GEMMDONE(pbat), (unsigned)((MALL / 256 / 8) * (NPROJ / 256))); gmask0 = 1u << pbat; }
+            prep_rows(args, args.ws, layer, pbat * SEQ, SEQ, MLAT + pbat * LCTX, LCTX, prank * (NWAVES * 64) + F.tid, pgrp * NWAVES * 64);
+            asm volatile("s_waitcnt vmcnt(0)" ::: "memory"); __syncthreads();
+            if (F.tid == 0) __hip_atomic_fetch_add(F.ctl + CW_FLAGS + 2048 + 64 * (8 * layer + pbat), 1u, RLX_AGENT);
+        }
+        if (IN(pb + 3)) { MKFRAME(); mixer_phase(F, args, layer, 0, gmask0);
 #ifdef REP_D
             for (int rep = 1; rep <= REP_D; ++rep) { xcd_barrier(bar); mixer_phase(F, args, layer, rep); }
 #endif
             if (IN(pb + 5)) xcd_barrier(bar); }
         if (IN(pb + 5)) { MKFRAME();
-            pg8::Gemm g{XN, Wout_t, Mrows, DM, DM, DM}; pg8::StaticOrder S; S.init(MLAT, DM, F.G, (int)blockIdx.x, DM / 64);
+            pg8::Gemm g{XN, Wout_t, Mrows, DM, DM, DM}; pg8::StaticOrder S; S.init(MLAT, DM, F.G, (int)blockIdx.x, DM / 64); S.bmode = bm ? 2 : 0;
             pg8::EpiStore<0> E{BIG, DM, SLAB, (size_t)MCTX * DM, MLAT};
             if constexpr (layer == 0) {
                 pg8::SplitKOrder K; K.init(MLAT / 256, MCTX / 256, DM / 256, 8, DM / 8, F.G, (int)blockIdx.x); pg8::ComboOrder C; C.init(S, K);
@@ -1181,32 +1288,44 @@
                 pg8::gemm_phase<pg8::EpiStore<0>, pg8::ComboOrder, true, true>(F.lds + RING_OFF, g, C, E);
             } else pg8::gemm_phase<pg8::EpiStore<0>, pg8::StaticOrder, true, true>(F.lds + RING_OFF, g, S, E);
 #endif
-            SEAM(pb + 5);
+            if (bm) PUBLISH_CNT(FDONE(cls), (layer == 0 ? 2 : 1) * GEMM_UNITS_OF_WG(256)); else SEAM(pb + 5);
         }
         if (IN(pb + 6)) { MKFRAME();
             RowPass P{layer == 0 ? (const void*)args.in[0] : (const void*)XB, layer == 0 ? args.in[2] : XC, BIG, XB, layer == 0 ? XC : nullptr, XN, MODL + 2048, NG + DM, NG + 2 * DM, MODL + 4096, MODL + 3072, Mrows, layer == 0 ? SLAB : nullptr};
-            row_pass<layer, 1>(F, P);
+            if (bm) WAIT_CNT_RP(FDONE(cls), layer == 0 ? 64u : 32u);
+            row_pass<layer, 1>(F, P, RRANGE(Mrows));
 #if (REP_X & 8)
-            if (layer == 0) { xcd_barrier(bar); row_pass<layer, 1>(F, P); }
-#endif
-            SEAM(pb + 6);
+            if (layer == 0) { xcd_barrier(bar); row_pass<layer, 1>(F, P, RRANGE(Mrows)); }
+#endif
+            SEAM_LIGHT(pb + 6);
         }
         if (IN(pb + 7)) { MKFRAME();
-            pg8::Gemm g{XN, W1_t, Mrows, DFF, DM, DM}; pg8::StaticOrder S; S.init(Mrows, DFF, F.G, (int)blockIdx.x, DM / 64);
+            pg8::Gemm g{XN, W1_t, Mrows, DFF, DM, DM}; pg8::StaticOrder S; S.init(Mrows, DFF, F.G, (int)blockIdx.x, DM / 64); S.bmode = bm ? (layer == 0 ? 1 : 2) : 0;
             pg8::EpiStore<2> E{BIG, DFF, nullptr, 0, 0};
-            pg8::gemm_phase<pg8::EpiStore<2>, pg8::StaticOrder, true, true>(F.lds + RING_OFF, g, S, E);
-            if constexpr (layer == 0) convert_weights(F, args, 1, 2);
+            const bool hsplit = layer == 0 && F.G == 256;
+            if (hsplit) { pg8::HOrder HO; HO.s = S; HO.lat = HLAT(cls); HO.ctx = HCTX(cls); HO.k = 0;
+                pg8::gemm_phase<pg8::EpiStore<2>, pg8::HOrder, true, true>(F.lds + RING_OFF, g, HO, E);
+            } else pg8::gemm_phase<pg8::EpiStore<2>, pg8::StaticOrder, true, true>(F.lds + RING_OFF, g, S, E);
+            if (bm && !hsplit) {
+                asm volatile("s_waitcnt vmcnt(0)" ::: "memory"); __syncthreads();
+                if (F.tid == 0) { const int nun = ((Mrows / 256) * (DFF / 256) - (int)blockIdx.x + F.G - 1) / F.G; __hip_atomic_fetch_add(HDONE((int)blockIdx.x & 7), (unsigned)nun, RLX_AGENT); }
+            }
 #if (REP_GSEL & 4)
             xcd_barrier(bar); pg8::gemm_phase<pg8::EpiStore<2>, pg8::StaticOrder, true, true>(F.lds + RING_OFF, g, S, E);
 #endif
-            SEAM(pb + 7);
+            if (!bm) SEAM(pb + 7);
         }
         if (IN(pb + 8)) { MKFRAME();
-            pg8::Gemm g{BIG, W2_t, Mrows, DM, DFF, DFF}; pg8::StaticOrder S; S.init(MLAT, DM, F.G, (int)blockIdx.x, DFF / 64);
+            pg8::Gemm g{BIG, W2_t, Mrows, DM, DFF, DFF}; pg8::StaticOrder S; S.init(MLAT, DM, F.G, (int)blockIdx.x, DFF / 64); S.bmode = bm ? 2 : 0;
             pg8::EpiStore<0> E{XN, DM, SLAB, (size_t)MCTX * DM, MLAT};
+            const bool hsplit = layer == 0 && F.G == 256;
+            if (hsplit) WAIT_CNT(HLAT(cls), 128u);
+            else if (bm) WAIT_CNT(HDONE((int)blockIdx.x & 7), (unsigned)((Mrows / 256 / 8) * (DFF / 256)));
             if constexpr (layer == 0) {
-                pg8::SplitKOrder K; K.init(MLAT / 256, MCTX / 256, DM / 256, 8, DFF / 8, F.G, (int)blockIdx.x); pg8::ComboOrder C; C.init(S, K);
-                pg8::gemm_phase<pg8::EpiStore<0>, pg8::ComboOrder, true, true>(F.lds + RING_OFF, g, C, E);
+                if (hsplit) { pg8::I0Order IO; IO.s = S; IO.x = cls; IO.r = (int)blockIdx.x >> 3; IO.kslice = DFF / 4; IO.ctx = HCTX(cls); IO.need = 16u; IO.ready = false;
+                    pg8::gemm_phase<pg8::EpiStore<0>, pg8::I0Order, true, true>(F.lds + RING_OFF, g, IO, E);
+                } else { pg8::SplitKOrder K; K.init(MLAT / 256, MCTX / 256, DM / 256, 4, DFF / 4, F.G, (int)blockIdx.x); pg8::ComboOrder C; C.init(S, K);
+                    pg8::gemm_phase<pg8::EpiStore<0>, pg8::ComboOrder, true, true>(F.lds + RING_OFF, g, C, E); }
             } else pg8::gemm_phase<pg8::EpiStore<0>, pg8::StaticOrder, true, true>(F.lds + RING_OFF, g, S, E);
 #if (REP_GSEL & 8)
             xcd_barrier(bar); if constexpr (layer == 0) {
@@ -1214,7 +1333,7 @@
                 pg8::gemm_phase<pg8::EpiStore<0>, pg8::ComboOrder, true, true>(F.lds + RING_OFF, g, C, E);
             } else pg8::gemm_phase<pg8::EpiStore<0>, pg8::StaticOrder, true, true>(F.lds + RING_OFF, g, S, E);
 #endif
-            SEAM(pb + 8);
+            if (bm) PUBLISH_CNT(IDONE_L(layer, cls), (layer == 0 ? 2 : 1) * GEMM_UNITS_OF_WG(256)); else SEAM(pb + 8);
         }
     }
 __global__ void __launch_bounds__(NWAVES * 64, 2) fwd_kernel(Args args) {
@@ -1224,10 +1343,16 @@
     __syncthreads();
     XcdBarrier bar; bar.bar = (unsigned*)((gu32*)(args.ws + WS_CTL) + CW_BAR); bar.x = 0; bar.st = nullptr;
     if (!MK_PER_PHASE) bar = xcd_barrier_post((unsigned*)((gu32*)(args.ws + WS_CTL) + CW_BAR), (volatile LAS unsigned*)(ldsb + MISC_OFF) + 8);
+    if (!MK_PER_PHASE && threadIdx.x == 0) (void)__hip_atomic_fetch_or(CLSMASK((int)blockIdx.x & 7), 1u << (bar.x & 15u), RLX_AGENT);
     const int lo = args.ph_lo, hi = args.ph_hi;
 
     if (IN(0)) { MKFRAME(); mod_phase(F, args); convert_weights(F, args, 0, 0);
-        SEAM(0); }
+        SEAM(0);
+        if (!MK_PER_PHASE && (gridDim.x % 8u) == 0u) {
+            if (F.wave == 0) { const unsigned m = F.lane < 8 ? __hip_atomic_load(CLSMASK(F.lane), RLX_AGENT) : 1u; const bool ok = __popc(m) == 1;
+                const bool all1 = __all(ok); if (F.lane == 0) F.MISC[40] = all1 ? 1u : 0u; }
+            __syncthreads();
+        } }
     layer_body<0>(ldsb, args, bar, lo, hi);
     layer_body<1>(ldsb, args, bar, lo, hi);
 #ifdef REP_BAR
@@ -1235,7 +1360,9 @@
 #endif
     if (IN(19)) { MKFRAME();
         RowPass P{XB, XC, XN, args.out, nullptr, nullptr, MOD + 9 * 6144 + 5120, args.in[6] + 7 * DM, nullptr, nullptr, nullptr, MLAT, nullptr};
-        row_pass<1, 0>(F, P);
+        const bool bm = (gridDim.x % 8u) == 0u; const int cls = (int)blockIdx.x & 7, pgw = (((int)gridDim.x - cls + 7) >> 3) * NWAVES;
+        if (bm) WAIT_CNT_RP(IDONE_L(1, cls), 32u);
+        row_pass<1, 0>(F, P, RRANGE(MLAT));
     }
 }
 
```

Result: faster. 1.239 ms (-4.4%).
